# Kernel tuning notes

Measured on AMD Instinct MI355X. Metric: run time of the kernel, lower is better.

The kernel has to match this reference:

```python
"""Hybrid bidirectional encoder trunk (DEPTH post-norm DeepNorm layers) applied with shared weights to two request groups.

Each layer: x <- LN(alpha*x + Mixer(x)); x <- LN(alpha*x + ExpertChoiceMoE(x)).
Mixer: one combined input projection whose columns feed three parallel token mixers
(A: 2-D neighbourhood attention with learned 2-D relative bias, B: LongNet dilated
sliding-window attention with rotary, C: bidirectional gated DeltaNet with centred short
convolution), each projected to D_MODEL, merged with per-channel sigmoid gates computed
from the input, then one output projection.
Inputs: x_prompt (BATCH, SEQ, D_MODEL), x_sample (DEC_BATCH, DEC_SEQ, D_MODEL), weights.
Outputs: (y_prompt (BATCH, SEQ, D_MODEL), y_sample (DEC_BATCH, DEC_SEQ, D_MODEL)).
"""
import math
import jax, jax.numpy as jnp
from jax import lax
import numpy as np

D_MODEL = 1024
BATCH = 16
SEQ = 4096
DEPTH = 2
DEC_BATCH = 1
DEC_SEQ = 16384

HEAD_DIM = 64
H_NA = 4
H_DIL = 6
H_GDN = 6
W_NA = H_NA * HEAD_DIM
W_DIL = H_DIL * HEAD_DIM
W_GDN = H_GDN * HEAD_DIM
GRID_W = 64
NA_KH = 8
NA_KW = 16
NA_QB = 16
NA_BAND = 32
DIL_PATTERN = ((128, 1), (512, 4), (2048, 16))
DIL_HPG = H_DIL // len(DIL_PATTERN)
BAND_Q = 64
ROPE_THETA = 10000.0
GDN_CHUNK = 64
CONV_K = 5
N_EXPERTS = 16
D_EXPERT = 2048
EC_FACTOR = 2
N_BRANCH = 3
D_IN = 3 * W_NA + 3 * W_DIL + 4 * W_GDN + 4 * H_GDN + N_BRANCH * D_MODEL
DN_ALPHA = (2 * DEPTH) ** 0.25
DN_BETA = (8 * DEPTH) ** -0.25
LN_EPS = 1e-5
NORM_EPS = 1e-6


def layer_norm(x, g, b):
    xf = x.astype(jnp.float32)
    mu = jnp.mean(xf, axis=-1, keepdims=True)
    var = jnp.mean(jnp.square(xf - mu), axis=-1, keepdims=True)
    return ((xf - mu) * lax.rsqrt(var + LN_EPS) * g + b).astype(x.dtype)


def rope(x, pos):
    half = x.shape[-1] // 2
    inv = ROPE_THETA ** (-jnp.arange(half, dtype=jnp.float32) / half)
    ang = pos.astype(jnp.float32)[:, None] * inv[None, :]
    cos, sin = jnp.cos(ang)[:, None, :], jnp.sin(ang)[:, None, :]
    x1, x2 = x[..., :half], x[..., half:]
    return jnp.concatenate([x1 * cos - x2 * sin, x1 * sin + x2 * cos], axis=-1)


def neighbourhood_attention(q, k, v, rpb):
    b, s, h, dh = q.shape
    rows = s // GRID_W
    kh = min(NA_KH, rows)
    n_cb = GRID_W // NA_QB
    r = jnp.arange(rows)
    row_idx = jnp.clip(r - kh // 2, 0, rows - kh)[:, None] + jnp.arange(kh)[None, :]
    band_start = jnp.clip(jnp.arange(n_cb) * NA_QB - (NA_BAND - NA_QB) // 2, 0, GRID_W - NA_BAND)
    col_idx = band_start[:, None] + jnp.arange(NA_BAND)[None, :]
    qc = jnp.arange(n_cb)[:, None] * NA_QB + jnp.arange(NA_QB)[None, :]
    win_start = jnp.clip(qc - NA_KW // 2, 0, GRID_W - NA_KW)
    kcol = col_idx[:, None, :]
    col_ok = (kcol >= win_start[:, :, None]) & (kcol < win_start[:, :, None] + NA_KW)
    dr = row_idx - r[:, None] + (NA_KH - 1)
    dc = jnp.clip(kcol - qc[:, :, None], -(NA_KW - 1), NA_KW - 1) + (NA_KW - 1)
    bias = rpb[:, dr[:, None, None, :, None], dc[None, :, :, None, :]]
    qg = q.astype(jnp.float32).reshape(b, rows, n_cb, NA_QB, h, dh) * dh ** -0.5
    kg = k.astype(jnp.float32).reshape(b, rows, GRID_W, h, dh)
    vg = v.astype(jnp.float32).reshape(b, rows, GRID_W, h, dh)
    gi_r, gi_c = row_idx[:, None, :, None], col_idx[None, :, None, :]
    kn = kg[:, gi_r, gi_c]
    vn = vg[:, gi_r, gi_c]
    sc = jnp.einsum('brjqhd,brjiwhd->bhrjqiw', qg, kn) + bias
    sc = jnp.where(col_ok[:, :, None, :], sc, -jnp.inf)
    p = jax.nn.softmax(sc, axis=(-2, -1))
    o = jnp.einsum('bhrjqiw,brjiwhd->brjqhd', p, vn)
    return o.reshape(b, s, h * dh)


def banded_attention(q, k, v, half):
    n, L, h, dh = q.shape
    qb = min(BAND_Q, L)
    nb = -(-L // qb)
    Lp = nb * qb
    width = qb + 2 * half
    qp = jnp.pad(q.astype(jnp.float32), ((0, 0), (0, Lp - L), (0, 0), (0, 0))).reshape(n, nb, qb, h, dh)
    pad_kv = ((0, 0), (half, Lp - L + half), (0, 0), (0, 0))
    kp = jnp.pad(k.astype(jnp.float32), pad_kv)
    vp = jnp.pad(v.astype(jnp.float32), pad_kv)
    starts = jnp.arange(nb) * qb
    kidx = starts[:, None] + jnp.arange(width)[None, :]
    kb = kp[:, kidx]
    vb = vp[:, kidx]
    qpos = starts[:, None] + jnp.arange(qb)[None, :]
    kpos = (kidx - half)[:, None, :]
    valid = (jnp.abs(qpos[:, :, None] - kpos) <= half) & (kpos >= 0) & (kpos < L)
    sc = jnp.einsum('nbqhd,nbkhd->nhbqk', qp, kb) * dh ** -0.5
    sc = jnp.where(valid, sc, -jnp.inf)
    m = jnp.max(sc, axis=-1, keepdims=True)
    p = jnp.exp(sc - m)
    den = jnp.sum(p, axis=-1)
    den_t = jnp.moveaxis(den, 1, -1)
    o = jnp.einsum('nhbqk,nbkhd->nbqhd', p, vb) / den_t[..., None]
    o = o.reshape(n, Lp, h, dh)[:, :L]
    m_t = jnp.moveaxis(m[..., 0], 1, -1).reshape(n, Lp, h)[:, :L]
    return o, m_t, den_t.reshape(n, Lp, h)[:, :L]


def dilated_attention(q, k, v):
    b, s, h, dh = q.shape
    outs, maxes, dens = [], [], []
    for g, (win, dil) in enumerate(DIL_PATTERN):
        lo, hi = g * DIL_HPG, (g + 1) * DIL_HPG
        half = win // (2 * dil)
        L = s // dil

        def to_classes(t):
            t = t[:, :, lo:hi].reshape(b, L, dil, DIL_HPG, dh)
            return jnp.swapaxes(t, 1, 2).reshape(b * dil, L, DIL_HPG, dh)

        def from_classes(t):
            rest = t.shape[2:]
            return jnp.swapaxes(t.reshape(b, dil, L, *rest), 1, 2).reshape(b, s, *rest)

        o, m, den = banded_attention(to_classes(q), to_classes(k), to_classes(v), half)
        outs.append(from_classes(o))
        maxes.append(from_classes(m))
        dens.append(from_classes(den))
    o = jnp.stack(outs)
    m = jnp.stack(maxes)
    den = jnp.stack(dens)
    wgt = den * jnp.exp(m - jnp.max(m, axis=0))
    o = jnp.sum(wgt[..., None] * o, axis=0) / jnp.sum(wgt, axis=0)[..., None]
    return o.reshape(b, s, DIL_HPG * dh)


def centred_depthwise_conv(x, w):
    c = x.shape[-1]
    return lax.conv_general_dilated(x, w[:, None, :].astype(x.dtype), window_strides=(1,),
                                    padding=[(CONV_K // 2, CONV_K // 2)],
                                    dimension_numbers=('NWC', 'WIO', 'NWC'), feature_group_count=c)


def l2_normalize(x):
    return x * lax.rsqrt(jnp.sum(jnp.square(x), axis=-1, keepdims=True) + NORM_EPS)


def gated_delta_chunked(q, k, v, beta, g):
    b, s, h, dk = q.shape
    c = GDN_CHUNK
    n = s // c

    def chunks(t):
        return jnp.moveaxis(t.reshape(b, n, c, h, -1), 3, 1)

    q = chunks(q) * dk ** -0.5
    k = chunks(k)
    v = chunks(v)
    beta = jnp.moveaxis(beta.reshape(b, n, c, h), 3, 1)
    gc = jnp.cumsum(jnp.moveaxis(g.reshape(b, n, c, h), 3, 1), axis=-1)
    incl = jnp.tril(jnp.ones((c, c), bool))
    strict = jnp.tril(jnp.ones((c, c), bool), -1)
    diff = gc[..., :, None] - gc[..., None, :]
    decay = jnp.where(incl, jnp.exp(jnp.where(incl, diff, 0.0)), 0.0)
    kb = k * beta[..., None]
    a_mat = jnp.where(strict, jnp.einsum('bhnid,bhnjd->bhnij', kb, k) * decay, 0.0)
    eye = jnp.eye(c, dtype=a_mat.dtype)
    t_mat = lax.linalg.triangular_solve(a_mat + eye, jnp.broadcast_to(eye, a_mat.shape),
                                        left_side=True, lower=True, unit_diagonal=True)
    w = jnp.einsum('bhnij,bhnjd->bhnid', t_mat, kb * jnp.exp(gc)[..., None])
    u = jnp.einsum('bhnij,bhnjd->bhnid', t_mat, v * beta[..., None])
    intra = jnp.where(incl, jnp.einsum('bhnid,bhnjd->bhnij', q, k) * decay, 0.0)
    q_dec = q * jnp.exp(gc)[..., None]
    k_dec = k * jnp.exp(gc[..., -1:] - gc)[..., None]
    g_last = jnp.exp(gc[..., -1])

    def step(state, inp):
        q_i, k_i, u_i, w_i, intra_i, gl_i = inp
        v_new = u_i - jnp.einsum('bhcd,bhde->bhce', w_i, state)
        o_i = jnp.einsum('bhcd,bhde->bhce', q_i, state) + jnp.einsum('bhij,bhje->bhie', intra_i, v_new)
        state = state * gl_i[..., None, None] + jnp.einsum('bhcd,bhce->bhde', k_i, v_new)
        return state, o_i

    xs = tuple(jnp.moveaxis(t, 2, 0) for t in (q_dec, k_dec, u, w, intra, g_last))
    state0 = jnp.zeros((b, h, dk, v.shape[-1]), q.dtype)
    _, o = lax.scan(step, state0, xs)
    o = jnp.moveaxis(jnp.moveaxis(o, 0, 2), 1, 3)
    return o.reshape(b, s, h, -1)


def gdn_branch(q, k, v, z, b_logit, a_logit, conv_w, a_log, dt_bias, norm_w):
    b, s, _ = q.shape
    qkv = jax.nn.silu(centred_depthwise_conv(jnp.concatenate([q, k, v], axis=-1), conv_w)).astype(jnp.float32)
    q, k, v = jnp.split(qkv, 3, axis=-1)
    q = l2_normalize(q.reshape(b, s, H_GDN, HEAD_DIM))
    k = l2_normalize(k.reshape(b, s, H_GDN, HEAD_DIM))
    v = v.reshape(b, s, H_GDN, HEAD_DIM)
    beta = jax.nn.sigmoid(b_logit.astype(jnp.float32)).reshape(b, s, 2, H_GDN)
    g = -jnp.exp(a_log) * jax.nn.softplus(a_logit.astype(jnp.float32).reshape(b, s, 2, H_GDN) + dt_bias)
    o_fwd = gated_delta_chunked(q, k, v, beta[:, :, 0], g[:, :, 0])
    rev = lambda t: jnp.flip(t, axis=1)
    o_bwd = rev(gated_delta_chunked(rev(q), rev(k), rev(v), rev(beta[:, :, 1]), rev(g[:, :, 1])))
    o = o_fwd + o_bwd
    o = o * lax.rsqrt(jnp.mean(jnp.square(o), axis=-1, keepdims=True) + NORM_EPS) * norm_w
    return o.reshape(b, s, W_GDN) * jax.nn.silu(z.astype(jnp.float32))


def token_mixer(x, w_in, na_rpb, conv_w, a_log, dt_bias, gdn_norm_w, w_br_na, w_br_dil, w_br_gdn, w_out):
    b, s, _ = x.shape
    proj = jnp.einsum('bsd,de->bse', x, w_in)
    sizes = (W_NA,) * 3 + (W_DIL,) * 3 + (W_GDN,) * 4 + (2 * H_GDN, 2 * H_GDN, N_BRANCH * D_MODEL)
    offsets = [int(o) for o in np.cumsum(sizes)[:-1]]
    qa, ka, va, qd, kd, vd, qc, kc, vc, zc, bc, ac, gates = jnp.split(proj, offsets, axis=-1)
    heads = lambda t, h: t.reshape(b, s, h, HEAD_DIM)
    o_na = neighbourhood_attention(heads(qa, H_NA), heads(ka, H_NA), heads(va, H_NA), na_rpb)
    pos = jnp.arange(s)
    o_dil = dilated_attention(rope(heads(qd, H_DIL).astype(jnp.float32), pos),
                              rope(heads(kd, H_DIL).astype(jnp.float32), pos), heads(vd, H_DIL))
    o_gdn = gdn_branch(qc, kc, vc, zc, bc, ac, conv_w, a_log, dt_bias, gdn_norm_w)
    gate = jax.nn.sigmoid(gates.astype(jnp.float32)).reshape(b, s, N_BRANCH, D_MODEL)
    br_na = jnp.einsum('bsw,wd->bsd', o_na.astype(x.dtype), w_br_na)
    br_dil = jnp.einsum('bsw,wd->bsd', o_dil.astype(x.dtype), w_br_dil)
    br_gdn = jnp.einsum('bsw,wd->bsd', o_gdn.astype(x.dtype), w_br_gdn)
    merged = gate[:, :, 0] * br_na + gate[:, :, 1] * br_dil + gate[:, :, 2] * br_gdn
    return jnp.einsum('bsd,de->bse', merged.astype(x.dtype), w_out)


def expert_choice_ffn(x, w_router, w_up, w_gate, w_down):
    b, s, d = x.shape
    n = b * s
    t = x.reshape(n, d)
    aff = jax.nn.softmax(jnp.einsum('nd,de->ne', t, w_router).astype(jnp.float32), axis=-1)
    cap = EC_FACTOR * n // N_EXPERTS
    gate, idx = lax.top_k(aff.T, cap)
    xe = t[idx]
    hid = jax.nn.silu(jnp.einsum('ecd,edf->ecf', xe, w_gate)) * jnp.einsum('ecd,edf->ecf', xe, w_up)
    ye = jnp.einsum('ecf,efd->ecd', hid, w_down) * gate[..., None].astype(x.dtype)
    y = jnp.zeros_like(t).at[idx.reshape(-1)].add(ye.reshape(-1, d))
    return y.reshape(b, s, d)


def trunk(x, w_in, na_rpb, conv_w, a_log, dt_bias, gdn_norm_w, w_br_na, w_br_dil, w_br_gdn, w_out,
          ln1_g, ln1_b, w_router, w_up, w_gate, w_down, ln2_g, ln2_b):
    for l in range(DEPTH):
        mix = token_mixer(x, w_in[l], na_rpb[l], conv_w[l], a_log[l], dt_bias[l], gdn_norm_w[l],
                          w_br_na[l], w_br_dil[l], w_br_gdn[l], w_out[l])
        x = layer_norm(DN_ALPHA * x + mix, ln1_g[l], ln1_b[l])
        ffn = expert_choice_ffn(x, w_router[l], w_up[l], w_gate[l], w_down[l])
        x = layer_norm(DN_ALPHA * x + ffn, ln2_g[l], ln2_b[l])
    return x


def setup_inputs(seed: int = 0) -> dict:
    key = jax.random.key(seed)
    ks = jax.random.split(key, 20)
    f32 = jnp.float32
    nrm = lambda k, shape, scale: jax.random.normal(k, shape, f32) * scale
    w_dil_out = DIL_HPG * HEAD_DIM
    dt = jnp.exp(jax.random.uniform(ks[6], (DEPTH, 2, H_GDN), f32, math.log(1e-3), math.log(1e-1)))
    return {
        'x_prompt': nrm(ks[0], (BATCH, SEQ, D_MODEL), 1.0),
        'x_sample': nrm(ks[1], (DEC_BATCH, DEC_SEQ, D_MODEL), 1.0),
        'w_in': nrm(ks[2], (DEPTH, D_MODEL, D_IN), D_MODEL ** -0.5),
        'na_rpb': nrm(ks[3], (DEPTH, H_NA, 2 * NA_KH - 1, 2 * NA_KW - 1), 0.1),
        'conv_w': nrm(ks[4], (DEPTH, CONV_K, 3 * W_GDN), CONV_K ** -0.5),
        'a_log': jnp.log(jax.random.uniform(ks[5], (DEPTH, 2, H_GDN), f32, 1.0, 16.0)),
        'dt_bias': dt + jnp.log(-jnp.expm1(-dt)),
        'gdn_norm_w': 1.0 + nrm(ks[7], (DEPTH, HEAD_DIM), 0.01),
        'w_br_na': nrm(ks[8], (DEPTH, W_NA, D_MODEL), W_NA ** -0.5 * DN_BETA),
        'w_br_dil': nrm(ks[9], (DEPTH, w_dil_out, D_MODEL), w_dil_out ** -0.5 * DN_BETA),
        'w_br_gdn': nrm(ks[10], (DEPTH, W_GDN, D_MODEL), W_GDN ** -0.5 * DN_BETA),
        'w_out': nrm(ks[11], (DEPTH, D_MODEL, D_MODEL), D_MODEL ** -0.5 * DN_BETA),
        'ln1_g': 1.0 + nrm(ks[12], (DEPTH, D_MODEL), 0.01),
        'ln1_b': nrm(ks[13], (DEPTH, D_MODEL), 0.01),
        'w_router': nrm(ks[14], (DEPTH, D_MODEL, N_EXPERTS), D_MODEL ** -0.5),
        'w_up': nrm(ks[15], (DEPTH, N_EXPERTS, D_MODEL, D_EXPERT), D_MODEL ** -0.5),
        'w_gate': nrm(ks[16], (DEPTH, N_EXPERTS, D_MODEL, D_EXPERT), D_MODEL ** -0.5),
        'w_down': nrm(ks[17], (DEPTH, N_EXPERTS, D_EXPERT, D_MODEL), D_EXPERT ** -0.5 * DN_BETA),
        'ln2_g': 1.0 + nrm(ks[18], (DEPTH, D_MODEL), 0.01),
        'ln2_b': nrm(ks[19], (DEPTH, D_MODEL), 0.01),
    }


def reference(x_prompt, x_sample, w_in, na_rpb, conv_w, a_log, dt_bias, gdn_norm_w, w_br_na, w_br_dil,
              w_br_gdn, w_out, ln1_g, ln1_b, w_router, w_up, w_gate, w_down, ln2_g, ln2_b):
    y_prompt = trunk(x_prompt, w_in, na_rpb, conv_w, a_log, dt_bias, gdn_norm_w, w_br_na, w_br_dil, w_br_gdn,
                     w_out, ln1_g, ln1_b, w_router, w_up, w_gate, w_down, ln2_g, ln2_b)
    y_sample = trunk(x_sample, w_in, na_rpb, conv_w, a_log, dt_bias, gdn_norm_w, w_br_na, w_br_dil, w_br_gdn,
                     w_out, ln1_g, ln1_b, w_router, w_up, w_gate, w_down, ln2_g, ln2_b)
    return (y_prompt, y_sample)
```

## Files before the change

### kernel.hip

```cpp
#include <hip/hip_runtime.h>
#include <stdint.h>
#include <stdio.h>

#define LAS __attribute__((address_space(3)))
#define DI __device__ __forceinline__
typedef unsigned short bf16_t;
typedef short bf16x8 __attribute__((ext_vector_type(8)));
typedef float f32x4 __attribute__((ext_vector_type(4)));
typedef float f32x2 __attribute__((ext_vector_type(2)));
typedef float f32x16 __attribute__((ext_vector_type(16)));
typedef unsigned u32x4 __attribute__((ext_vector_type(4)));
typedef unsigned u32x2 __attribute__((ext_vector_type(2)));
typedef __bf16 bf16x2v __attribute__((ext_vector_type(2)));

#ifndef MK_N_LAUNCHES
#define MK_N_LAUNCHES 1
#endif

constexpr int D = 1024, T_ALL = 81920, T_P = 65536, T_S = 16384, SLABMAX = 32768, NSLAB = 3;
constexpr int DIN = 6552, NPROJ = 3584;
constexpr int C_QA = 0, C_KA = 256, C_VA = 512, C_QD = 768, C_KD = 1152, C_VD = 1536, C_QC = 1920, C_KC = 2304, C_VC = 2688, C_ZC = 3072;
constexpr int NE = 16, DE = 2048, CAP_P = 8192, CAP_S = 2048, CAP = CAP_P + CAP_S;
constexpr float ALPHA = 1.41421356237f, LN_EPS = 1e-5f, NORM_EPS = 1e-6f;
constexpr size_t MiB = 1u << 20;
constexpr size_t WS_CTL = 0, WS_WIN = 1 * MiB, WS_WBR = 14 * MiB, WS_WOUT = 16 * MiB, WS_WGU = 18 * MiB, WS_WD = 82 * MiB, WS_XB8 = 114 * MiB, WS_WG8 = 194 * MiB, WS_XB = 210 * MiB;
constexpr size_t WS_AFF = 370 * MiB, WS_SLOT = 375 * MiB, WS_IDX = 380 * MiB, WS_GATEV = 381 * MiB, WS_CS = 382 * MiB, WS_BIG = 386 * MiB, WS_END = 1130 * MiB;
constexpr size_t B_PROJ = 0, B_GATES = 224 * MiB, B_BA = 416 * MiB, B_ONA = 420 * MiB, B_ODIL = 436 * MiB, B_OGDN = 452 * MiB, B_DILP = 476 * MiB, B_DILM = 500 * MiB, B_GSCR = 502 * MiB, B_MERGEF = 502 * MiB, B_MERGED = 630 * MiB;
constexpr size_t B_XY0 = 0, B_XY1 = 160 * MiB, B_HID = 320 * MiB;
constexpr int GSTRIDE = 41216;
constexpr int LDS_BYTES = 147456;
constexpr int LDS_MISC = 145408;

DI unsigned pk2(float lo, float hi) { f32x2 v = {lo, hi}; bf16x2v b = __builtin_convertvector(v, bf16x2v); return __builtin_bit_cast(unsigned, b); }
DI unsigned pk4_fp8(float a, float b, float c, float d) {
    int w = __builtin_amdgcn_cvt_pk_fp8_f32(a, b, 0, false); w = __builtin_amdgcn_cvt_pk_fp8_f32(c, d, w, true); return (unsigned)w; }
DI float bflo(unsigned u) { return __uint_as_float(u << 16); }
DI float bfhi(unsigned u) { return __uint_as_float(u & 0xffff0000u); }
DI float frcp(float x) { return __builtin_amdgcn_rcpf(x); }
DI float frsq(float x) { return __builtin_amdgcn_rsqf(x); }
DI float sigmoidf_(float x) { return frcp(1.0f + __expf(-x)); }
DI float siluf_(float x) { return x * frcp(1.0f + __expf(-x)); }
DI float wave_sum(float v) {
#pragma unroll
    for (int o = 1; o < 64; o <<= 1) v += __shfl_xor(v, o);
    return v;
}
#define MFMA32(a, b, c) __builtin_amdgcn_mfma_f32_32x32x16_bf16((a), (b), (c), 0, 0, 0)
DI int crow(int reg, int h) { return (reg & 3) + 8 * (reg >> 2) + 4 * h; }
DI f32x16 zero16() { f32x16 z; for (int i = 0; i < 16; ++i) z[i] = 0.f; return z; }
template <int S> DI bf16x8 pack8(const f32x16& x) {
    u32x4 p; p[0] = pk2(x[8 * S], x[8 * S + 1]); p[1] = pk2(x[8 * S + 2], x[8 * S + 3]); p[2] = pk2(x[8 * S + 4], x[8 * S + 5]); p[3] = pk2(x[8 * S + 6], x[8 * S + 7]);
    return __builtin_bit_cast(bf16x8, p);
}

namespace pg8 {
constexpr int BM = 256, BK = 64, HALF = 128, HTB = HALF * BK * 2, STAGE_BYTES = 8 * HTB, NXCD = 8, WGM = 8;
__host__ __device__ __forceinline__ int lds_byte(int r, int c) { const int st = (r >> 4) * 2 + (c >> 5), rr = r & 15, cc = c & 31, ob = rr * 64 + cc * 2; return st * 1024 + (ob ^ (((ob >> 9) & 1) << 5)); }
__host__ __device__ __forceinline__ void stage_rc(int b, int& R, int& C) { const int st = b / 1024, sb = b % 1024, swz = sb ^ (((sb >> 9) & 1) << 5); R = (st >> 1) * 16 + swz / 64; C = (st & 1) * 32 + (swz % 64) / 2; }
__host__ __device__ __forceinline__ int perm32(int rho) { const int n = rho >> 4, i = rho & 15; return 8 * (i >> 2) + 4 * n + (i & 3); }
struct Unit { int pm, pn; };
struct Gemm { const bf16_t* A; const bf16_t* Bt; int M, N, K; };
struct StaticOrder {
    int nM, nN, nwg, G, c;
    __device__ void init(int M, int N, int G_, int c_) { nM = M / BM; nN = N / BM; nwg = nM * nN; G = G_; c = c_; }
    __device__ bool next(int i, Unit& u) const {
        const long L = (long)i * G + c; if (L >= nwg) return false;
        int wgid = (int)L; { const int q = nwg / NXCD, r = nwg % NXCD, xcd = wgid % NXCD, off = wgid / NXCD; wgid = (xcd < r ? xcd * (q + 1) : r * (q + 1) + (xcd - r) * q) + off; }
        const int nig = WGM * nN, gid = wgid / nig, fm = gid * WGM, gsz = (nM - fm) < WGM ? (nM - fm) : WGM;
        u.pm = fm + ((wgid % nig) % gsz); u.pn = (wgid % nig) / gsz; return true;
    }
    __device__ __forceinline__ void a_ready(const Unit&) const {}
    __device__ __forceinline__ void done(const Unit&) const {}
};
struct MoeOrder {
    int nMe, nNe, per, total, G, c, xr, xc, rpx, cpx, share;
    __device__ void init(int nE, int nMe_, int nNe_, int G_, int c_) { nMe = nMe_; nNe = nNe_; per = nMe * nNe; total = nE * per; G = G_; c = c_;
        xc = (nNe % 2 == 0 && nNe >= 8) ? 2 : 1; xr = 8 / xc; rpx = nMe / xr; cpx = nNe / xc; share = rpx * cpx; }
    __device__ bool next(int i, Unit& u) const {
        if ((G & 7) == 0 && nMe % xr == 0) {
            const int x = c & 7, q = c >> 3, nq = G >> 3; const long j = (long)i * nq + q; if (j >= (long)(total / 8)) return false;
            const int e = (int)(j / share), r = (int)(j % share); const int pm = (x / xc) * rpx + r % rpx, pn = (x % xc) * cpx + r / rpx;
            u.pm = e * nMe + pm; u.pn = e * nNe + pn; return true;
        }
        const long L = (long)i * G + c; if (L >= total) return false;
        const int e = (int)(L / per), r = (int)(L % per);
        u.pm = e * nMe + r % nMe; u.pn = e * nNe + r / nMe; return true;
    }
    __device__ __forceinline__ void a_ready(const Unit&) const {}
    __device__ __forceinline__ void done(const Unit&) const {}
};

template <class Epi, class Sched>
__device__ __forceinline__ void gemm_phase(LAS unsigned char* lds, const Gemm g, const Sched& S, const Epi& E) {
    int tid = threadIdx.x; asm volatile("" : "+v"(tid));
    const int wid = __builtin_amdgcn_readfirstlane(tid >> 6), lane = tid & 63, wr = wid >> 2, wc = wid & 3, fr = lane & 15, fq = lane >> 4;
    int Kv = g.K; asm volatile("" : "+s"(Kv));
    const int K = Kv, nt = K / BK;
    unsigned voffA[2], voffB[2];
#pragma unroll
    for (int i = 0; i < 2; ++i) { int R, C; stage_rc(tid * 16 + i * 8192, R, C); const int Rb = Epi::PERM ? ((R & ~31) + perm32(R & 31)) : R;
        voffA[i] = (unsigned)(R * K + C) * 2u; voffB[i] = (unsigned)(Rb * K + C) * 2u; }
    const size_t kstep = (size_t)(BK * 2);
    const size_t hstep = (size_t)HALF * K * 2;
    const size_t tstep = 2 * hstep;
    const unsigned ldsw = (unsigned)wid * 1024u;
    const int aoff = lds_byte(wr * 64 + fr, fq * 8), boff = lds_byte(wc * 32 + fr, fq * 8);
#define PG8_SA(b, h) (((b) * 2 + (h)) * HTB)
#define PG8_SB(b, h) ((4 + (b) * 2 + (h)) * HTB)
#define PG8_STAGE(bufoff, gbase, voff) do { _Pragma("unroll") for (int _i = 0; _i < 2; ++_i) \
        __builtin_amdgcn_global_load_lds((const unsigned*)((const char*)(gbase) + (voff)[_i]), (LAS unsigned*)(lds + (bufoff) + ldsw + _i * 8192), 16, 0, 0); } while (0)
#define PG8_LD8(p) __builtin_shufflevector(*(const LAS v4i_*)(p), *(const LAS v4i_*)((p) + 1024), 0, 1, 2, 3, 4, 5, 6, 7)
#define PG8_LDA(dst, b, h) do { _Pragma("unroll") for (int m = 0; m < 4; ++m) { if constexpr (Epi::FP8) dst##8[m] = PG8_LD8(lds + PG8_SA(b, h) + aoff + m * 2048); \
        else { _Pragma("unroll") for (int k = 0; k < 2; ++k) dst[m][k] = *(const LAS bf16x8*)(lds + PG8_SA(b, h) + aoff + m * 2048 + k * 1024); } } } while (0)
#define PG8_LDB(dst, b, h) do { _Pragma("unroll") for (int n = 0; n < 2; ++n) { if constexpr (Epi::FP8) dst##8[n] = PG8_LD8(lds + PG8_SB(b, h) + boff + n * 2048); \
        else { _Pragma("unroll") for (int k = 0; k < 2; ++k) dst[n][k] = *(const LAS bf16x8*)(lds + PG8_SB(b, h) + boff + n * 2048 + k * 1024); } } } while (0)
#define PG8_MMA(ai, bj, At, Bt) do { __builtin_amdgcn_s_setprio(1); _Pragma("unroll") for (int m = 0; m < 4; ++m) _Pragma("unroll") for (int n = 0; n < 2; ++n) { \
        if constexpr (Epi::FP8) asm volatile("v_mfma_scale_f32_16x16x128_f8f6f4 %0, %1, %2, %0, %3, %3 op_sel_hi:[0,0,0]" : "+v"(acc[ai][bj][m][n]) : "v"(Bt##8[n]), "v"(At##8[m]), "v"(fp8_unit_scale));   \
        else { _Pragma("unroll") for (int k = 0; k < 2; ++k) acc[ai][bj][m][n] = __builtin_amdgcn_mfma_f32_16x16x32_bf16(Bt[n][k], At[m][k], acc[ai][bj][m][n], 0, 0, 0); } } \
        __builtin_amdgcn_s_setprio(0); } while (0)
#define PG8_WAIT_V(n) asm volatile("s_waitcnt vmcnt(" #n ")" ::: "memory")
#define PG8_WAIT_L(n) asm volatile("s_waitcnt lgkmcnt(" #n ")" ::: "memory")
#define PG8_BAR __builtin_amdgcn_s_barrier()
#define PG8_SCHED __builtin_amdgcn_sched_barrier(0)
    Unit cur, nxt; int ui = 0;
    if (!S.next(0, cur)) return;
    f32x4 acc[2][2][4][2];
#pragma unroll
    for (int a = 0; a < 2; ++a)
#pragma unroll
        for (int b = 0; b < 2; ++b)
#pragma unroll
            for (int m = 0; m < 4; ++m)
#pragma unroll
                for (int n = 0; n < 2; ++n) acc[a][b][m][n] = (f32x4){0.f, 0.f, 0.f, 0.f};
    typedef int v4i_ __attribute__((ext_vector_type(4))); typedef int v8i_ __attribute__((ext_vector_type(8)));
    bf16x8 At[4][2], B0[2][2], B1[2][2]; v8i_ At8[4], B08[2], B18[2];
    int fp8_unit_scale = 0x7F7F7F7F; asm volatile("" : "+v"(fp8_unit_scale));
    const char* cA = (const char*)g.A + (size_t)cur.pm * tstep; const char* cB = (const char*)g.Bt + (size_t)cur.pn * tstep;
    S.a_ready(cur);
    PG8_STAGE(PG8_SB(0, 0), cB, voffB); PG8_STAGE(PG8_SA(0, 0), cA, voffA); PG8_STAGE(PG8_SB(0, 1), cB + hstep, voffB); PG8_STAGE(PG8_SA(0, 1), cA + hstep, voffA);
    if (wr == 1) PG8_BAR;
    PG8_WAIT_V(4); PG8_BAR;
    PG8_STAGE(PG8_SB(1, 0), cB + kstep, voffB); PG8_STAGE(PG8_SA(1, 0), cA + kstep, voffA); PG8_STAGE(PG8_SB(1, 1), cB + hstep + kstep, voffB);
    PG8_WAIT_V(6); PG8_BAR;
    for (;;) {
        const bool has_next = S.next(ui + 1, nxt);
        const char* nA = has_next ? (const char*)g.A + (size_t)nxt.pm * tstep : cA; const char* nB = has_next ? (const char*)g.Bt + (size_t)nxt.pn * tstep : cB;
        for (int t = 0; t < nt; t += 2) {
            const bool last = (t == nt - 2);
            const char* a1 = cA + (size_t)(t + 1) * kstep;
            const char* a2 = last ? nA : cA + (size_t)(t + 2) * kstep; const char* b2 = last ? nB : cB + (size_t)(t + 2) * kstep;
            const char* a3 = a2 + kstep; const char* b3 = b2 + kstep;
            if (last && has_next) S.a_ready(nxt);
            if constexpr (Epi::SEG) { if (t == 4 || t == 6) { int tz = tid; asm volatile("" : "+v"(tz)); const int wz = __builtin_amdgcn_readfirstlane(tz >> 6), lz = tz & 63; E.mid(acc, cur, t == 4 ? 0 : 1, wz >> 2, wz & 3, lz & 15, lz >> 4); } }
            PG8_LDB(B0, 0, 0); PG8_SCHED; PG8_LDA(At, 0, 0); PG8_STAGE(PG8_SA(1, 1), a1 + hstep, voffA);
            PG8_WAIT_L(8); PG8_BAR; PG8_WAIT_L(0); PG8_MMA(0, 0, At, B0); PG8_BAR; PG8_SCHED;
            PG8_LDB(B1, 0, 1); PG8_STAGE(PG8_SB(0, 0), b2, voffB);
            PG8_BAR; PG8_WAIT_L(0); PG8_MMA(0, 1, At, B1); PG8_BAR;
            PG8_LDA(At, 0, 1); PG8_STAGE(PG8_SA(0, 0), a2, voffA);
            PG8_BAR; PG8_WAIT_L(0); PG8_MMA(1, 0, At, B0); PG8_BAR; PG8_SCHED;
            PG8_STAGE(PG8_SB(0, 1), b2 + hstep, voffB);
            PG8_WAIT_V(6); PG8_BAR; PG8_MMA(1, 1, At, B1); PG8_BAR;
            PG8_LDB(B0, 1, 0); PG8_SCHED; PG8_LDA(At, 1, 0); PG8_STAGE(PG8_SA(0, 1), a2 + hstep, voffA);
            PG8_WAIT_L(8); PG8_BAR; PG8_WAIT_L(0); PG8_MMA(0, 0, At, B0); PG8_BAR; PG8_SCHED;
            PG8_LDB(B1, 1, 1); PG8_STAGE(PG8_SB(1, 0), b3, voffB);
            PG8_BAR; PG8_WAIT_L(0); PG8_MMA(0, 1, At, B1); PG8_BAR;
            PG8_LDA(At, 1, 1); PG8_STAGE(PG8_SA(1, 0), a3, voffA);
            PG8_BAR; PG8_WAIT_L(0); PG8_MMA(1, 0, At, B0); PG8_BAR; PG8_SCHED;
            PG8_STAGE(PG8_SB(1, 1), b3 + hstep, voffB);
            PG8_WAIT_V(6); PG8_BAR; PG8_MMA(1, 1, At, B1); PG8_BAR;
        }
        if constexpr (Epi::FP8) asm volatile("s_nop 15\n\ts_nop 15\n\ts_nop 15" ::: "memory");
        { int tz = tid; asm volatile("" : "+v"(tz)); const int wz = __builtin_amdgcn_readfirstlane(tz >> 6), lz = tz & 63;
          E(acc, cur, wz >> 2, wz & 3, lz & 15, lz >> 4); } S.done(cur);
        if (!has_next) break;
#pragma unroll
        for (int a = 0; a < 2; ++a)
#pragma unroll
            for (int b = 0; b < 2; ++b)
#pragma unroll
                for (int m = 0; m < 4; ++m)
#pragma unroll
                    for (int n = 0; n < 2; ++n) acc[a][b][m][n] = (f32x4){0.f, 0.f, 0.f, 0.f};
        cur = nxt; cA = nA; cB = nB; ++ui;
    }
    PG8_WAIT_V(0);
    if (wr == 0) PG8_BAR;
    PG8_BAR;
#undef PG8_SA
#undef PG8_SB
#undef PG8_STAGE
#undef PG8_LDA
#undef PG8_LD8
#undef PG8_LDB
#undef PG8_MMA
#undef PG8_WAIT_V
#undef PG8_WAIT_L
#undef PG8_BAR
#undef PG8_SCHED
}

struct EpiInProj {
    static constexpr bool PERM = true, SEG = false, FP8 = false;
    bf16_t* O; float* BA;
    __device__ __forceinline__ void operator()(const f32x4 (&acc)[2][2][4][2], const Unit& u, int wr, int wc, int fr, int fq) const {
        const int row0 = u.pm * BM + wr * 64 + fr, col0 = u.pn * BM + wc * 32 + 8 * fq;
        const bool sig = false, ba = (u.pn == 13) && (wc == 0) && (fq < 3);
#pragma unroll
        for (int ai = 0; ai < 2; ++ai)
#pragma unroll
            for (int m = 0; m < 4; ++m) { int row = row0 + ai * HALF + m * 16; asm volatile("" : "+v"(row)); bf16_t* rowp = O + (size_t)row * NPROJ + col0;
#pragma unroll
                for (int bj = 0; bj < 2; ++bj) { f32x4 v0 = acc[ai][bj][m][0], v1 = acc[ai][bj][m][1];
                    if (sig) {
#pragma unroll
                        for (int j = 0; j < 4; ++j) { v0[j] = sigmoidf_(v0[j]); v1[j] = sigmoidf_(v1[j]); } }
                    u32x4 w; w.x = pk2(v0[0], v0[1]); w.y = pk2(v0[2], v0[3]); w.z = pk2(v1[0], v1[1]); w.w = pk2(v1[2], v1[3]);
                    *(u32x4*)(rowp + bj * HALF) = w;
                    if (bj == 1 && ba) { float* bp = BA + (size_t)row * 32 + 8 * fq; *(f32x4*)bp = v0; *(f32x4*)(bp + 4) = v1; } } }
    }
};
struct EpiGates {
    static constexpr bool PERM = true, SEG = false, FP8 = true;
    u32x4* G;
    __device__ __forceinline__ void operator()(const f32x4 (&acc)[2][2][4][2], const Unit& u, int wr, int wc, int fr, int fq) const {
#pragma unroll
        for (int ai = 0; ai < 2; ++ai)
#pragma unroll
            for (int m = 0; m < 4; ++m) {
                unsigned boff = (unsigned)(((u.pm * 12 + u.pn) * (16 * 512) + ((wr * 4 + wc) * 64 + fq * 16 + fr)) * 16 + ((ai * 4 + m) * 2) * 8192); asm volatile("" : "+v"(boff));
#pragma unroll
                for (int bj = 0; bj < 2; ++bj) { f32x4 v0 = acc[ai][bj][m][0] * 0.03125f, v1 = acc[ai][bj][m][1] * 0.03125f;
#pragma unroll
                    for (int j = 0; j < 4; ++j) { v0[j] = sigmoidf_(v0[j]); v1[j] = sigmoidf_(v1[j]); }
                    u32x4 w; w.x = pk2(v0[0], v0[1]); w.y = pk2(v0[2], v0[3]); w.z = pk2(v1[0], v1[1]); w.w = pk2(v1[2], v1[3]);
                    *(u32x4*)((unsigned char*)G + (boff + bj * 8192)) = w; }
                asm volatile("" ::: "memory"); }
    }
};
struct EpiGateCat {
    static constexpr bool PERM = true, SEG = true, FP8 = false;
    const u32x4* GT; bf16_t* MB;
    __device__ __forceinline__ void mid(f32x4 (&acc)[2][2][4][2], const Unit& u, int seg, int wr, int wc, int fr, int fq) const {
#pragma unroll
        for (int ai = 0; ai < 2; ++ai) {
            int toff = (wr * 4 + wc) * 64 + fq * 16 + fr; asm volatile("" : "+v"(toff));
            const u32x4* ga = GT + ((size_t)u.pm * 12 + seg * 4 + u.pn) * (16 * 512) + toff; const u32x4* gb = ga + (size_t)4 * 16 * 512;
            u32x4 A_[4][2], B_[4][2];
#pragma unroll
            for (int m = 0; m < 4; ++m)
#pragma unroll
                for (int bj = 0; bj < 2; ++bj) { A_[m][bj] = ga[((ai * 4 + m) * 2 + bj) * 512]; B_[m][bj] = gb[((ai * 4 + m) * 2 + bj) * 512]; }
#pragma unroll
            for (int m = 0; m < 4; ++m)
#pragma unroll
                for (int bj = 0; bj < 2; ++bj) { const u32x4 a_ = A_[m][bj], b_ = B_[m][bj]; f32x4& v0 = acc[ai][bj][m][0]; f32x4& v1 = acc[ai][bj][m][1];
                    v0[0] *= bflo(a_.x) * frcp(bflo(b_.x)); v0[1] *= bfhi(a_.x) * frcp(bfhi(b_.x)); v0[2] *= bflo(a_.y) * frcp(bflo(b_.y)); v0[3] *= bfhi(a_.y) * frcp(bfhi(b_.y));
                    v1[0] *= bflo(a_.z) * frcp(bflo(b_.z)); v1[1] *= bfhi(a_.z) * frcp(bfhi(b_.z)); v1[2] *= bflo(a_.w) * frcp(bflo(b_.w)); v1[3] *= bfhi(a_.w) * frcp(bfhi(b_.w)); }
            asm volatile("" ::: "memory"); }
    }
    __device__ __forceinline__ void operator()(const f32x4 (&acc)[2][2][4][2], const Unit& u, int wr, int wc, int fr, int fq) const {
        const int row0 = u.pm * BM + wr * 64 + fr, col0 = u.pn * BM + wc * 32 + 8 * fq;
#pragma unroll
        for (int ai = 0; ai < 2; ++ai) {
            int rowb = row0 + ai * HALF; asm volatile("" : "+v"(rowb)); bf16_t* mp0 = MB + (size_t)rowb * D + col0;
            int toff = (wr * 4 + wc) * 64 + fq * 16 + fr; asm volatile("" : "+v"(toff));
            const u32x4* gc = GT + ((size_t)u.pm * 12 + 8 + u.pn) * (16 * 512) + toff;
            u32x4 gw[4][2];
#pragma unroll
            for (int m = 0; m < 4; ++m)
#pragma unroll
                for (int bj = 0; bj < 2; ++bj) gw[m][bj] = gc[((ai * 4 + m) * 2 + bj) * 512];
#pragma unroll
            for (int m = 0; m < 4; ++m)
#pragma unroll
                for (int bj = 0; bj < 2; ++bj) { const u32x4 g_ = gw[m][bj]; const f32x4 v0 = acc[ai][bj][m][0], v1 = acc[ai][bj][m][1]; u32x4 w;
                    w.x = pk2(v0[0] * bflo(g_.x), v0[1] * bfhi(g_.x)); w.y = pk2(v0[2] * bflo(g_.y), v0[3] * bfhi(g_.y)); w.z = pk2(v1[0] * bflo(g_.z), v1[1] * bfhi(g_.z)); w.w = pk2(v1[2] * bflo(g_.w), v1[3] * bfhi(g_.w));
                    *(u32x4*)(mp0 + (size_t)(m * 16) * D + bj * HALF) = w; }
            asm volatile("" ::: "memory"); }
    }
};
struct EpiRes {
    static constexpr bool PERM = true, SEG = false, FP8 = false;
    const bf16_t* XR; bf16_t* H;
    __device__ __forceinline__ void operator()(const f32x4 (&acc)[2][2][4][2], const Unit& u, int wr, int wc, int fr, int fq) const {
        const int row0 = u.pm * BM + wr * 64 + fr, col0 = u.pn * BM + wc * 32 + 8 * fq;
#pragma unroll
        for (int ai = 0; ai < 2; ++ai) {
            int rowb = row0 + ai * HALF; asm volatile("" : "+v"(rowb)); const size_t off0 = (size_t)rowb * D + col0;
            u32x4 xr[4][2];
#pragma unroll
            for (int m = 0; m < 4; ++m)
#pragma unroll
                for (int bj = 0; bj < 2; ++bj) xr[m][bj] = *(const u32x4*)(XR + off0 + (size_t)(m * 16) * D + bj * HALF);
#pragma unroll
            for (int m = 0; m < 4; ++m)
#pragma unroll
                for (int bj = 0; bj < 2; ++bj) { const u32x4 x = xr[m][bj]; const f32x4 v0 = acc[ai][bj][m][0], v1 = acc[ai][bj][m][1]; u32x4 w;
                    w.x = pk2(bflo(x.x) * ALPHA + v0[0], bfhi(x.x) * ALPHA + v0[1]); w.y = pk2(bflo(x.y) * ALPHA + v0[2], bfhi(x.y) * ALPHA + v0[3]);
                    w.z = pk2(bflo(x.z) * ALPHA + v1[0], bfhi(x.z) * ALPHA + v1[1]); w.w = pk2(bflo(x.w) * ALPHA + v1[2], bfhi(x.w) * ALPHA + v1[3]);
                    *(u32x4*)(H + off0 + (size_t)(m * 16) * D + bj * HALF) = w; }
            asm volatile("" ::: "memory"); }
    }
};
struct EpiSwiglu {
    static constexpr bool PERM = true, SEG = false, FP8 = true;
    unsigned char* HID;
    __device__ __forceinline__ void operator()(const f32x4 (&acc)[2][2][4][2], const Unit& u, int wr, int wc, int fr, int fq) const {
        const int row0 = u.pm * BM + wr * 64 + fr, col0 = (u.pn & 15) * 128 + wc * 32 + 8 * fq;
#pragma unroll
        for (int ai = 0; ai < 2; ++ai)
#pragma unroll
            for (int m = 0; m < 4; ++m) { const f32x4 g0 = acc[ai][0][m][0] * 0.03125f, g1 = acc[ai][0][m][1] * 0.03125f, u0 = acc[ai][1][m][0] * 0.03125f, u1 = acc[ai][1][m][1] * 0.03125f;
                f32x4 h0, h1;
#pragma unroll
                for (int j = 0; j < 4; ++j) { h0[j] = siluf_(g0[j]) * u0[j]; h1[j] = siluf_(g1[j]) * u1[j]; }
                u32x2 w; w.x = pk4_fp8(h0[0], h0[1], h0[2], h0[3]); w.y = pk4_fp8(h1[0], h1[1], h1[2], h1[3]);
                int rowi = row0 + ai * HALF + m * 16; asm volatile("" : "+v"(rowi));
                *(u32x2*)(HID + (size_t)rowi * DE + col0) = w; asm volatile("" ::: "memory"); }
    }
};
struct EpiDown {
    static constexpr bool PERM = true, SEG = false, FP8 = true;
    bf16_t* Y; const float* GV;
    __device__ __forceinline__ void operator()(const f32x4 (&acc)[2][2][4][2], const Unit& u, int wr, int wc, int fr, int fq) const {
        const int row0 = u.pm * BM + wr * 64 + fr, col0 = (u.pn & 3) * BM + wc * 32 + 8 * fq;
        float gvs[2][4];
#pragma unroll
        for (int ai = 0; ai < 2; ++ai)
#pragma unroll
            for (int m = 0; m < 4; ++m) gvs[ai][m] = GV[row0 + ai * HALF + m * 16];
#pragma unroll
        for (int ai = 0; ai < 2; ++ai)
#pragma unroll
            for (int m = 0; m < 4; ++m) { int row = row0 + ai * HALF + m * 16; asm volatile("" : "+v"(row)); const float gv = gvs[ai][m] * 0.03125f;
#pragma unroll
                for (int bj = 0; bj < 2; ++bj) { const f32x4 v0 = acc[ai][bj][m][0] * gv, v1 = acc[ai][bj][m][1] * gv;
                    u32x4 w; w.x = pk2(v0[0], v0[1]); w.y = pk2(v0[2], v0[3]); w.z = pk2(v1[0], v1[1]); w.w = pk2(v1[2], v1[3]);
                    *(u32x4*)(Y + (size_t)row * D + col0 + bj * HALF) = w; } }
    }
};
}

#define XB_TMO      128
#define XB_XCNT(j)  (256  + 64 * (j))
#define XB_XSUB(j)  (1280 + 64 * (j))
#define XB_XGEN(j)  (2304 + 64 * (j))
#define XB_TOP      3328
#define XB_TOPGEN   3392
#define XCD_BAR_WORDS 3456
#define XB_SPIN_CAP (1u << 22)
__device__ __forceinline__ unsigned xb_ld(unsigned* p)              { return __hip_atomic_load(p, __ATOMIC_RELAXED, __HIP_MEMORY_SCOPE_AGENT); }
__device__ __forceinline__ unsigned xb_add(unsigned* p, unsigned v) { return __hip_atomic_fetch_add(p, v, __ATOMIC_RELAXED, __HIP_MEMORY_SCOPE_AGENT); }
__device__ __forceinline__ unsigned xb_xcc_id() { return (unsigned)__builtin_amdgcn_s_getreg((3 << 11) | 20) & 0xFu; }
#define XB_SPIN(cond, bar) do { unsigned _sp = 0; while (cond) { __builtin_amdgcn_s_sleep(1); \
    if ((++_sp & 255u) == 0u) { if (xb_ld(&(bar)[XB_TMO])) break; if (_sp > XB_SPIN_CAP) { atomicAdd(&(bar)[XB_TMO], 1u); break; } } } } while (0)
struct XcdBarrier { unsigned* bar; unsigned x; volatile LAS unsigned* st; };
__device__ __forceinline__ XcdBarrier xcd_barrier_post(unsigned* bar, volatile LAS unsigned* st) {
    XcdBarrier b; b.bar = bar; b.x = xb_xcc_id(); b.st = st;
    if (threadIdx.x == 0) (void)xb_add(&bar[XB_XCNT(b.x)], 1u);
    return b;
}
__device__ __forceinline__ void xcd_barrier_complete(unsigned* bar, unsigned x, unsigned& nloc, unsigned& nx) {
    const unsigned G = gridDim.x * gridDim.y * gridDim.z;
    unsigned sum, cnt, mine, sp = 0u;
    for (;;) {
        sum = 0u; cnt = 0u; mine = 0u;
#pragma unroll
        for (unsigned j = 0; j < 16; ++j) { const unsigned c = xb_ld(&bar[XB_XCNT(j)]); sum += c; cnt += (c > 0u) ? 1u : 0u; }
        mine = xb_ld(&bar[XB_XCNT(x)]);
        if (sum == G) break;
        __builtin_amdgcn_s_sleep(1);
        if ((++sp & 255u) == 0u) { if (xb_ld(&bar[XB_TMO])) break; if (sp > XB_SPIN_CAP) { atomicAdd(&bar[XB_TMO], 1u); break; } }
    }
    nloc = mine > 0u ? mine : 1u; nx = cnt > 0u ? cnt : 1u;
}
__device__ __forceinline__ void xcd_barrier(const XcdBarrier& b) {
    asm volatile("s_waitcnt vmcnt(0)" ::: "memory");
    __syncthreads();
    if (threadIdx.x == 0) {
        unsigned* bar = b.bar; asm volatile("" : "+s"(bar));
        __builtin_amdgcn_s_waitcnt(0);
        unsigned nloc = b.st[0], nx = b.st[1];
        if (nloc == 0u) { xcd_barrier_complete(bar, b.x, nloc, nx); b.st[0] = nloc; b.st[1] = nx; }
        const unsigned old = xb_add(&bar[XB_XSUB(b.x)], 1u);
        const unsigned gen = old / nloc;
        if (old + 1u == (gen + 1u) * nloc) {
            __builtin_amdgcn_fence(__ATOMIC_RELEASE, "agent");
            asm volatile("s_waitcnt vmcnt(0)" ::: "memory");
            const unsigned og = xb_add(&bar[XB_TOP], 1u);
            const unsigned tg = og / nx;
            if (og + 1u == (tg + 1u) * nx) xb_add(&bar[XB_TOPGEN], 1u);
            else XB_SPIN(xb_ld(&bar[XB_TOPGEN]) == tg, bar);
            __builtin_amdgcn_fence(__ATOMIC_ACQUIRE, "agent");
            xb_add(&bar[XB_XGEN(b.x)], 1u);
            asm volatile("s_waitcnt vmcnt(0)" ::: "memory");
        } else {
            XB_SPIN(xb_ld(&bar[XB_XGEN(b.x)]) == gen, bar);
            __builtin_amdgcn_fence(__ATOMIC_ACQUIRE, "agent");
            asm volatile("s_waitcnt vmcnt(0)" ::: "memory");
        }
    }
    __syncthreads();
}

struct Args { const float* in[20]; float* out; unsigned char* ws; int ph_lo, ph_hi; };
typedef const __attribute__((address_space(4))) Args* KArgs;
DI KArgs kargs() { KArgs p = (KArgs)__builtin_amdgcn_kernarg_segment_ptr(); asm volatile("" : "+s"(p)); return p; }
struct Ctx {
    float* out; unsigned char* ws;
    int tid, lane, wave, G, bid;
    int layer, slab;
    int nseq, seqlen;
    int stok, sbase;
    int dry;
};
#define WSP(T, off) ((T*)(c.ws + (off)))
#define BIGP(T, off) ((T*)(c.ws + WS_BIG + (off)))

__device__ const float INV_FREQ[32] = {1.000000000e+00f, 7.498942018e-01f, 5.623413324e-01f, 4.216965139e-01f, 3.162277639e-01f, 2.371373773e-01f, 1.778279394e-01f, 1.333521456e-01f, 1.000000015e-01f, 7.498942316e-02f, 5.623413250e-02f, 4.216964915e-02f, 3.162277490e-02f, 2.371373773e-02f, 1.778279431e-02f, 1.333521400e-02f, 9.999999776e-03f, 7.498942316e-03f, 5.623413250e-03f, 4.216964822e-03f, 3.162277630e-03f, 2.371373819e-03f, 1.778279431e-03f, 1.333521446e-03f, 1.000000047e-03f, 7.498941850e-04f, 5.623413017e-04f, 4.216965172e-04f, 3.162277571e-04f, 2.371373703e-04f, 1.778279402e-04f, 1.333521504e-04f};
DI void tr_item(const float* src, long src_ld, int src_col0, int nvalid, int kvalid, bf16_t* dst, long dst_ld, int dst_row0, int k0, LAS float* scr, int lane) {
    float tv[32];
#pragma unroll
    for (int i = 0; i < 32; ++i) { const int kk = 2 * i + (lane >> 5), cc = lane & 31;
        tv[i] = 0.f; if ((k0 + kk) < kvalid && cc < nvalid) tv[i] = src[(size_t)(k0 + kk) * src_ld + src_col0 + cc]; }
#pragma unroll
    for (int i = 0; i < 32; ++i) { const int kk = 2 * i + (lane >> 5), cc = lane & 31; scr[kk * 33 + cc] = tv[i]; }
    asm volatile("s_waitcnt lgkmcnt(0)" ::: "memory");
    const int c8 = lane & 7;
#pragma unroll
    for (int j = 0; j < 4; ++j) { const int n = (lane >> 3) + 8 * j; const LAS float* s = scr + (8 * c8) * 33 + n;
        u32x4 o; o.x = pk2(s[0 * 33], s[1 * 33]); o.y = pk2(s[2 * 33], s[3 * 33]); o.z = pk2(s[4 * 33], s[5 * 33]); o.w = pk2(s[6 * 33], s[7 * 33]);
        *(u32x4*)(dst + (size_t)(dst_row0 + n) * dst_ld + k0 + 8 * c8) = o; }
    asm volatile("s_waitcnt lgkmcnt(0)" ::: "memory");
}
DI void tr_item8(const float* src, long src_ld, int src_col0, int kvalid, unsigned char* dst, long dst_ld, int dst_row0, int k0, float scale, LAS float* scr, int lane) {
    float tv[32];
#pragma unroll
    for (int i = 0; i < 32; ++i) { const int kk = 2 * i + (lane >> 5), cc = lane & 31; tv[i] = 0.f; if ((k0 + kk) < kvalid) tv[i] = src[(size_t)(k0 + kk) * src_ld + src_col0 + cc]; }
#pragma unroll
    for (int i = 0; i < 32; ++i) { const int kk = 2 * i + (lane >> 5), cc = lane & 31; scr[kk * 33 + cc] = tv[i]; }
    asm volatile("s_waitcnt lgkmcnt(0)" ::: "memory");
    const int c8 = lane & 7;
#pragma unroll
    for (int j = 0; j < 4; ++j) { const int n = (lane >> 3) + 8 * j; const LAS float* s = scr + (8 * c8) * 33 + n;
        u32x2 o; o.x = pk4_fp8(s[0 * 33] * scale, s[1 * 33] * scale, s[2 * 33] * scale, s[3 * 33] * scale); o.y = pk4_fp8(s[4 * 33] * scale, s[5 * 33] * scale, s[6 * 33] * scale, s[7 * 33] * scale);
        *(u32x2*)(dst + (size_t)(dst_row0 + n) * dst_ld + k0 + 8 * c8) = o; }
    asm volatile("s_waitcnt lgkmcnt(0)" ::: "memory");
}
DI void phase_weights(KArgs args, LAS unsigned char* lds, const Ctx& c) {
    const int l = c.layer, lane = c.lane;
    LAS float* scr = (LAS float*)(lds + c.wave * 8448);
    const int gw = c.bid * 8 + c.wave, NGW = c.G * 8;
    constexpr int I_IN = 16 * 112 + 16 * 96, I_NA = 4 * 32, I_DIL = 2 * 32, I_GDN = 6 * 32, I_OUT = 16 * 32, I_GU1 = 16 * 128, I_D1 = 32 * 32;
    constexpr int NITEMS = I_IN + I_NA + I_DIL + I_GDN + I_OUT + 16 * I_GU1 + 16 * I_D1;
    for (int it = gw; it < NITEMS; it += NGW) {
        int r = it;
        const float* src; long sld; int sc0, nv = 32, kv; bf16_t* dst; long dld; int dr0, k0;
        if (r < 16 * 112) { const int kb = r / 112, nb = r % 112, n0 = 32 * nb; src = args->in[2] + (size_t)l * D * DIN; sld = DIN; kv = D;
            sc0 = n0; nv = 3480 - n0; if (nv < 0) { nv = 0; sc0 = 0; } if (nv > 32) nv = 32;
            dst = WSP(bf16_t, WS_WIN); dld = D; dr0 = n0; k0 = 64 * kb; }
        else if (r < I_IN) { const int q = r - 16 * 112, kb = q / 96, nb = q % 96;
            tr_item8(args->in[2] + (size_t)l * D * DIN, DIN, 3480 + 32 * nb, D, WSP(unsigned char, WS_WG8), D, 32 * nb, 64 * kb, 32.0f, scr, lane); continue; }
        else if ((r -= I_IN) < I_NA) { const int kb = r / 32, nb = r % 32; src = args->in[8] + (size_t)l * 256 * D; sld = D; sc0 = 32 * nb; kv = 256; dst = WSP(bf16_t, WS_WBR); dld = 768; dr0 = 32 * nb; k0 = 64 * kb; }
        else if ((r -= I_NA) < I_DIL) { const int kb = r / 32, nb = r % 32; src = args->in[9] + (size_t)l * 128 * D; sld = D; sc0 = 32 * nb; kv = 128; dst = WSP(bf16_t, WS_WBR) + 256; dld = 768; dr0 = 32 * nb; k0 = 64 * kb; }
        else if ((r -= I_DIL) < I_GDN) { const int kb = r / 32, nb = r % 32; src = args->in[10] + (size_t)l * 384 * D; sld = D; sc0 = 32 * nb; kv = 384; dst = WSP(bf16_t, WS_WBR) + 384; dld = 768; dr0 = 32 * nb; k0 = 64 * kb; }
        else if ((r -= I_GDN) < I_OUT) { const int kb = r / 32, nb = r % 32; src = args->in[11] + (size_t)l * D * D; sld = D; sc0 = 32 * nb; kv = D; dst = WSP(bf16_t, WS_WOUT); dld = D; dr0 = 32 * nb; k0 = 64 * kb; }
        else if ((r -= I_OUT) < 16 * I_GU1) { const int e = r / I_GU1, q = r % I_GU1, kb = q / 128, nb = q % 128, n0 = 32 * nb, j = n0 >> 8, rr = n0 & 255;
            tr_item8((rr < 128 ? args->in[16] : args->in[15]) + ((size_t)l * NE + e) * D * DE, DE, 128 * j + (rr & 127), D, WSP(unsigned char, WS_WGU) + (size_t)e * 4096 * D, D, n0, 64 * kb, 32.0f, scr, lane); continue; }
        else { r -= 16 * I_GU1; const int e = r / I_D1, q = r % I_D1, kb = q / 32, nb = q % 32;
            tr_item8(args->in[17] + ((size_t)l * NE + e) * DE * D, D, 32 * nb, DE, WSP(unsigned char, WS_WD) + (size_t)e * D * DE, DE, 32 * nb, 64 * kb, 32.0f, scr, lane); continue; }
        tr_item(src, sld, sc0, nv, kv, dst, dld, dr0, k0, scr, lane);
    }
    if (l == 0) {
        for (int t = gw; t < T_ALL; t += NGW) {
            const float* xr = (t < T_P) ? args->in[0] + (size_t)t * D : args->in[1] + (size_t)(t - T_P) * D;
            bf16_t* o = WSP(bf16_t, WS_XB) + (size_t)t * D;
#pragma unroll
            for (int j = 0; j < 4; ++j) { const f32x4 v = *(const f32x4*)(xr + 4 * lane + 256 * j); u32x2 w; w.x = pk2(v[0], v[1]); w.y = pk2(v[2], v[3]); *(u32x2*)(o + 4 * lane + 256 * j) = w;
                *(unsigned*)(WSP(unsigned char, WS_XB8) + (size_t)t * D + 4 * lane + 256 * j) = pk4_fp8(v[0], v[1], v[2], v[3]); }
        }
        float* cs = WSP(float, WS_CS);
        for (int i = c.bid * 512 + c.tid; i < 16384 * 32; i += c.G * 512) { const int pos = i >> 5, k = i & 31;
            const float inv = INV_FREQ[k];
            const float ang = (float)pos * inv;
            cs[pos * 64 + k] = cosf(ang); cs[pos * 64 + 32 + k] = sinf(ang); }
    }
}

constexpr int TLD = 72, TILEB = 64 * TLD * 2;
DI int tsw(int row) { return ((row >> 4) & 3) << 3; }
template <bool SA = false, bool SB = false> DI f32x16 mm_tile(const LAS bf16_t* A, const LAS bf16_t* Bt, int m0, int n0, int lane) {
    f32x16 acc = zero16(); const int r = lane & 31, hh = lane >> 5; const int sa = SA ? tsw(m0 + r) : 0, sb = SB ? tsw(n0 + r) : 0;
#pragma unroll
    for (int ks = 0; ks < 4; ++ks) { const bf16x8 a = *(const LAS bf16x8*)(A + (m0 + r) * TLD + ((16 * ks + 8 * hh) ^ sa)); const bf16x8 b = *(const LAS bf16x8*)(Bt + (n0 + r) * TLD + ((16 * ks + 8 * hh) ^ sb)); acc = MFMA32(a, b, acc); }
    return acc;
}

constexpr int PI_P0 = 0, PI_P1 = 9216, PI_INTRA = 18432, PI_AM = 27648, PI_TT = 45056, PI_TD0 = 54272, PI_TD1 = 60416, PI_PM = 65024, PI_VEC = 71168, PI_BYTES = 72704;
constexpr int PI_WT = PI_AM, PI_UT = PI_TD0;
DI void gdn_prep_pair(KArgs args, LAS unsigned char* L0, const Ctx& c, int pu) {
    int tid = c.tid; asm volatile("" : "+v"(tid)); const int lane = tid & 63, wave = __builtin_amdgcn_readfirstlane(tid >> 6), l = c.layer;
    const int dir = wave >> 2, wg = wave & 3, tg = tid & 255, head = pu % 6, gch = pu / 6, inst = (gch * 6 + head) * 2 + dir;
    const int cps = c.seqlen >> 6, seq = gch / cps, n = gch % cps;
    const bf16_t* PROJ = BIGP(bf16_t, B_PROJ); const float* BA = BIGP(float, B_BA);
    unsigned char* G = BIGP(unsigned char, B_GSCR) + (size_t)inst * GSTRIDE;
    LAS unsigned char* L = L0 + dir * PI_BYTES;
    LAS bf16_t* P0 = (LAS bf16_t*)(L + PI_P0); LAS bf16_t* P1 = (LAS bf16_t*)(L + PI_P1); LAS bf16_t* INTRA = (LAS bf16_t*)(L + PI_INTRA);
    LAS float* AM = (LAS float*)(L + PI_AM); LAS bf16_t* TT = (LAS bf16_t*)(L + PI_TT);
    LAS float* TD0 = (LAS float*)(L + PI_TD0); LAS float* TD1 = (LAS float*)(L + PI_TD1); LAS float* PM = (LAS float*)(L + PI_PM);
    LAS float* GV = (LAS float*)(L + PI_VEC); LAS float* BV = GV + 64; LAS float* GC = GV + 128;
    LAS bf16_t* WT = (LAS bf16_t*)(L + PI_WT); LAS bf16_t* UT = (LAS bf16_t*)(L + PI_UT);
    const int ia = tg >> 3, p = tg & 7;
    LAS float* XQ = (LAS float*)(L0 + PI_AM);
    LAS float* XK = (LAS float*)(L0 + PI_TT);
    LAS float* XV = (LAS float*)(L0 + PI_BYTES + PI_AM);
    {   float q1[8], k1[8], v1[8];
#pragma unroll
        for (int j = 0; j < 8; ++j) { q1[j] = 0.f; k1[j] = 0.f; v1[j] = 0.f; }
        const float* cw = args->in[4] + (size_t)l * 5 * 1152 + 64 * head + 8 * p;
        const int tr = ia + 32 * dir;
        u32x4 rqa[5], rka[5], rva[5];
#pragma unroll
        for (int tp = 0; tp < 5; ++tp) { const int pp = n * 64 + tr + tp - 2, ppc = pp < 0 ? 0 : (pp >= c.seqlen ? c.seqlen - 1 : pp);
            const bf16_t* rp = PROJ + (size_t)(seq * c.seqlen + ppc) * NPROJ + 64 * head + 8 * p;
            rqa[tp] = *(const u32x4*)(rp + C_QC); rka[tp] = *(const u32x4*)(rp + C_KC); rva[tp] = *(const u32x4*)(rp + C_VC); }
#pragma unroll
        for (int tp = 0; tp < 5; ++tp) { const float* w = cw + tp * 1152;
            const f32x4 wq0 = *(const f32x4*)w, wq1 = *(const f32x4*)(w + 4), wk0 = *(const f32x4*)(w + 384), wk1 = *(const f32x4*)(w + 388), wv0 = *(const f32x4*)(w + 768), wv1 = *(const f32x4*)(w + 772);
            const int pp = n * 64 + tr + tp - 2; const bool inr = (pp >= 0 && pp < c.seqlen);
            { u32x4 rq = rqa[tp], rk = rka[tp], rv = rva[tp];
                if (!inr) { rq = (u32x4){0u, 0u, 0u, 0u}; rk = rq; rv = rq; }
#pragma unroll
                for (int j = 0; j < 4; ++j) { const float a0 = (j < 2) ? wq0[2 * j] : wq1[2 * j - 4], a1 = (j < 2) ? wq0[2 * j + 1] : wq1[2 * j - 3];
                    const float b0 = (j < 2) ? wk0[2 * j] : wk1[2 * j - 4], b1 = (j < 2) ? wk0[2 * j + 1] : wk1[2 * j - 3];
                    const float c0 = (j < 2) ? wv0[2 * j] : wv1[2 * j - 4], c1 = (j < 2) ? wv0[2 * j + 1] : wv1[2 * j - 3];
                    q1[2 * j] += a0 * bflo(rq[j]); q1[2 * j + 1] += a1 * bfhi(rq[j]);
                    k1[2 * j] += b0 * bflo(rk[j]); k1[2 * j + 1] += b1 * bfhi(rk[j]);
                    v1[2 * j] += c0 * bflo(rv[j]); v1[2 * j + 1] += c1 * bfhi(rv[j]); } } }
        float sq = 0.f, sk = 0.f;
#pragma unroll
        for (int j = 0; j < 8; ++j) { q1[j] = siluf_(q1[j]); k1[j] = siluf_(k1[j]); v1[j] = siluf_(v1[j]); sq += q1[j] * q1[j]; sk += k1[j] * k1[j]; }
        sq += __shfl_xor(sq, 1); sq += __shfl_xor(sq, 2); sq += __shfl_xor(sq, 4);
        sk += __shfl_xor(sk, 1); sk += __shfl_xor(sk, 2); sk += __shfl_xor(sk, 4);
        const float rq_ = 0.125f * frsq(sq + NORM_EPS), rk_ = frsq(sk + NORM_EPS);
        f32x4 o0, o1;
        o0[0] = q1[0] * rq_; o0[1] = q1[1] * rq_; o0[2] = q1[2] * rq_; o0[3] = q1[3] * rq_; o1[0] = q1[4] * rq_; o1[1] = q1[5] * rq_; o1[2] = q1[6] * rq_; o1[3] = q1[7] * rq_;
        *(LAS f32x4*)(XQ + tr * 64 + 8 * p) = o0; *(LAS f32x4*)(XQ + tr * 64 + 8 * p + 4) = o1;
        o0[0] = k1[0] * rk_; o0[1] = k1[1] * rk_; o0[2] = k1[2] * rk_; o0[3] = k1[3] * rk_; o1[0] = k1[4] * rk_; o1[1] = k1[5] * rk_; o1[2] = k1[6] * rk_; o1[3] = k1[7] * rk_;
        *(LAS f32x4*)(XK + tr * 64 + 8 * p) = o0; *(LAS f32x4*)(XK + tr * 64 + 8 * p + 4) = o1;
        o0[0] = v1[0]; o0[1] = v1[1]; o0[2] = v1[2]; o0[3] = v1[3]; o1[0] = v1[4]; o1[1] = v1[5]; o1[2] = v1[6]; o1[3] = v1[7];
        *(LAS f32x4*)(XV + tr * 64 + 8 * p) = o0; *(LAS f32x4*)(XV + tr * 64 + 8 * p + 4) = o1; }
#pragma unroll
    for (int h2 = 0; h2 < 2; ++h2) {
        if (p == 0) { const int i = ia + 32 * h2, tokl = dir ? 63 - i : i; const float* bar = BA + (size_t)(seq * c.seqlen + n * 64 + tokl) * 32;
            const float bl = bar[dir * 6 + head], al = bar[12 + dir * 6 + head];
            const float xx = al + args->in[6][l * 12 + dir * 6 + head];
            const float sp = xx > 20.f ? xx : log1pf(expf(xx));
            GV[i] = -expf(args->in[5][l * 12 + dir * 6 + head]) * sp; BV[i] = sigmoidf_(bl); } }
    __syncthreads();
    float q[2][8], k[2][8], v[2][8];
#pragma unroll
    for (int h2 = 0; h2 < 2; ++h2) { const int i = ia + 32 * h2, tokl = dir ? 63 - i : i;
        const f32x4 a0 = *(const LAS f32x4*)(XQ + tokl * 64 + 8 * p), a1 = *(const LAS f32x4*)(XQ + tokl * 64 + 8 * p + 4), b0 = *(const LAS f32x4*)(XK + tokl * 64 + 8 * p), b1 = *(const LAS f32x4*)(XK + tokl * 64 + 8 * p + 4),
                    c0 = *(const LAS f32x4*)(XV + tokl * 64 + 8 * p), c1 = *(const LAS f32x4*)(XV + tokl * 64 + 8 * p + 4);
#pragma unroll
        for (int j = 0; j < 4; ++j) { q[h2][j] = a0[j]; q[h2][4 + j] = a1[j]; k[h2][j] = b0[j]; k[h2][4 + j] = b1[j]; v[h2][j] = c0[j]; v[h2][4 + j] = c1[j]; } }
    float gcl_;
    { float x = GV[lane];
#pragma unroll
        for (int o = 1; o < 64; o <<= 1) { const float y = __shfl_up(x, o); if (lane >= o) x += y; }
        if (wg == 0) GC[lane] = x;
        gcl_ = x; }
    const float gc0 = __shfl(gcl_, ia), gc1 = __shfl(gcl_, ia + 32), gcl = __shfl(gcl_, 63);
#pragma unroll
    for (int h2 = 0; h2 < 2; ++h2) { const int i = ia + 32 * h2; u32x4 wq, wk;
#pragma unroll
        for (int j = 0; j < 4; ++j) { wq[j] = pk2(q[h2][2 * j], q[h2][2 * j + 1]); wk[j] = pk2(k[h2][2 * j], k[h2][2 * j + 1]); }
        *(LAS u32x4*)(P0 + i * TLD + 8 * p) = wq; *(LAS u32x4*)(P1 + i * TLD + 8 * p) = wk; }
    __syncthreads();
    { const int mat = wg >> 1, mt = wg & 1, hh = lane >> 5;
#pragma unroll
        for (int nt = 0; nt < 2; ++nt) { const int jc = 32 * nt + (lane & 31);
            const f32x16 a = mm_tile(mat ? P0 : P1, P1, 32 * mt, 32 * nt, lane);
            const float gj = GC[jc];
#pragma unroll
            for (int r = 0; r < 16; ++r) { const int ii = 32 * mt + crow(r, hh); const float gi = GC[ii];
                if (mat == 0) AM[ii * 68 + jc] = (jc < ii) ? BV[ii] * a[r] * __expf(gi - gj) : 0.f;
                else INTRA[ii * TLD + jc] = (bf16_t)(pk2((jc <= ii) ? a[r] * __expf(gi - gj) : 0.f, 0.f) & 0xffffu); } } }
    __syncthreads();
    if (wg == dir) {
        const int b = lane >> 5, cidx = lane & 31; float t[32];
#pragma unroll
        for (int ii = 0; ii < 32; ++ii) t[ii] = (ii == cidx) ? 1.f : 0.f;
        const LAS float* Ab = AM + (32 * b) * 68 + 32 * b;
#pragma unroll
        for (int ii = 1; ii < 32; ++ii) { float acc = 0.f;
#pragma unroll
            for (int j4 = 0; j4 < ii; j4 += 4) { const f32x4 a4 = *(const LAS f32x4*)(Ab + ii * 68 + j4);
                acc += a4[0] * t[j4]; acc += a4[1] * t[j4 + 1]; acc += a4[2] * t[j4 + 2]; acc += a4[3] * t[j4 + 3]; }
            t[ii] -= acc; }
        LAS float* td = b ? TD1 : TD0; const int tds = b ? 36 : 48;
#pragma unroll
        for (int ii = 0; ii < 32; ++ii) { td[ii * tds + cidx] = t[ii]; TT[(32 * b + ii) * TLD + 32 * b + cidx] = (bf16_t)(pk2(t[ii], 0.f) & 0xffffu); }
    }
#pragma unroll
    for (int h2 = 0; h2 < 2; ++h2) { const int i = ia + 32 * h2; const float be = BV[i], eg = __expf(h2 ? gc1 : gc0);
#pragma unroll
        for (int j = 0; j < 8; ++j) { const int d = 8 * p + j, o_ = d * TLD + (i ^ tsw(d)); P0[o_] = (bf16_t)(pk2(k[h2][j] * be * eg, 0.f) & 0xffffu); P1[o_] = (bf16_t)(pk2(v[h2][j] * be, 0.f) & 0xffffu); } }
    { unsigned zz; asm volatile("v_mov_b32 %0, 0" : "=v"(zz)); u32x2 z; z.x = zz; z.y = zz; *(LAS u32x2*)(TT + (tg >> 3) * TLD + 32 + 4 * (tg & 7)) = z; }
    __syncthreads();
    { const int qi = wg >> 1, qj = wg & 1, r16 = lane & 15, g4 = lane >> 4; f32x4 pc = {0.f, 0.f, 0.f, 0.f};
#pragma unroll
        for (int kk = 0; kk < 8; ++kk) pc = __builtin_amdgcn_mfma_f32_16x16x4f32(AM[(32 + 16 * qi + r16) * 68 + 4 * kk + g4], TD0[(4 * kk + g4) * 48 + 16 * qj + r16], pc, 0, 0, 0);
#pragma unroll
        for (int r = 0; r < 4; ++r) PM[(16 * qi + 4 * g4 + r) * 48 + 16 * qj + r16] = pc[r]; }
    __syncthreads();
    { const int qi = wg >> 1, qj = wg & 1, r16 = lane & 15, g4 = lane >> 4; f32x4 pc = {0.f, 0.f, 0.f, 0.f};
#pragma unroll
        for (int kk = 0; kk < 8; ++kk) pc = __builtin_amdgcn_mfma_f32_16x16x4f32(TD1[(16 * qi + r16) * 36 + 4 * kk + g4], PM[(4 * kk + g4) * 48 + 16 * qj + r16], pc, 0, 0, 0);
#pragma unroll
        for (int r = 0; r < 4; ++r) TT[(32 + 16 * qi + 4 * g4 + r) * TLD + 16 * qj + r16] = (bf16_t)(pk2(-pc[r], 0.f) & 0xffffu); }
    __syncthreads();
    { const int which = wg >> 1, mt = wg & 1, hh = lane >> 5;
#pragma unroll
        for (int nt = 0; nt < 2; ++nt) { const int dc = 32 * nt + (lane & 31);
            const f32x16 a = mm_tile<false, true>(TT, which ? P1 : P0, 32 * mt, 32 * nt, lane);
            LAS bf16_t* dst = (which ? UT : WT) + dc * TLD; const int sw = tsw(dc);
#pragma unroll
            for (int g = 0; g < 4; ++g) { u32x2 w; w.x = pk2(a[4 * g], a[4 * g + 1]); w.y = pk2(a[4 * g + 2], a[4 * g + 3]); *(LAS u32x2*)(dst + ((32 * mt + 8 * g + 4 * hh) ^ sw)) = w; } } }
    __syncthreads();
#pragma unroll
    for (int h2 = 0; h2 < 2; ++h2) { const int i = ia + 32 * h2; const float gci = h2 ? gc1 : gc0, eg = __expf(gci), ekd = __expf(gcl - gci); u32x4 wqd;
#pragma unroll
        for (int j = 0; j < 4; ++j) wqd[j] = pk2(q[h2][2 * j] * eg, q[h2][2 * j + 1] * eg);
        *(LAS u32x4*)(P1 + i * TLD + 8 * p) = wqd;
#pragma unroll
        for (int j = 0; j < 8; ++j) { const int d = 8 * p + j; P0[d * TLD + (i ^ tsw(d))] = (bf16_t)(pk2(k[h2][j] * ekd, 0.f) & 0xffffu); } }
    __syncthreads();
    { const int hh = lane >> 5, rr = lane & 31;
        if (wg == 0) {
#pragma unroll
            for (int t4 = 0; t4 < 4; ++t4) { const int mtb = t4 >> 1, nta = t4 & 1; const f32x16 a = mm_tile<true, true>(WT, P0, 32 * mtb, 32 * nta, lane);
                f32x16 na; for (int r = 0; r < 16; ++r) na[r] = -a[r];
                *(bf16x8*)(G + (size_t)((nta * 4 + 2 * mtb) * 64 + lane) * 16) = pack8<0>(na); *(bf16x8*)(G + (size_t)((nta * 4 + 2 * mtb + 1) * 64 + lane) * 16) = pack8<1>(na); }
        } else if (wg == 1) {
#pragma unroll
            for (int t4 = 0; t4 < 4; ++t4) { const int mta = t4 >> 1, nte = t4 & 1; const f32x16 a = mm_tile<true, true>(P0, UT, 32 * mta, 32 * nte, lane);
                bf16x8* dp = (bf16x8*)(G + 8192 + (size_t)((nte * 2 + mta) * 64 + lane) * 32); dp[0] = pack8<0>(a); dp[1] = pack8<1>(a); }
        } else if (wg == 2) {
#pragma unroll
            for (int t4 = 0; t4 < 4; ++t4) { const int mtb = t4 >> 1, nti = t4 & 1; const f32x16 a = mm_tile<true, false>(WT, INTRA, 32 * mtb, 32 * nti, lane);
                f32x16 qe; const LAS bf16_t* qd = P1 + (32 * nti + rr) * TLD + 32 * mtb + 4 * hh;
#pragma unroll
                for (int g = 0; g < 4; ++g) { const u32x2 w = *(const LAS u32x2*)(qd + 8 * g); qe[4 * g] = bflo(w.x) - a[4 * g]; qe[4 * g + 1] = bfhi(w.x) - a[4 * g + 1]; qe[4 * g + 2] = bflo(w.y) - a[4 * g + 2]; qe[4 * g + 3] = bfhi(w.y) - a[4 * g + 3]; }
                *(bf16x8*)(G + 16384 + (size_t)((nti * 4 + 2 * mtb) * 64 + lane) * 16) = pack8<0>(qe); *(bf16x8*)(G + 16384 + (size_t)((nti * 4 + 2 * mtb + 1) * 64 + lane) * 16) = pack8<1>(qe); }
        } else {
#pragma unroll
            for (int t4 = 0; t4 < 4; ++t4) { const int mti = t4 >> 1, nte = t4 & 1; const f32x16 a = mm_tile<false, true>(INTRA, UT, 32 * mti, 32 * nte, lane);
                bf16x8* dp = (bf16x8*)(G + 24576) + (size_t)((nte * 2 + mti) * 2) * 64 + lane; dp[0] = pack8<0>(a); dp[64] = pack8<1>(a); }
            if (lane == 0) *(float*)(G + 40960) = __expf(gcl);
        } }
    __syncthreads();
}

DI void pv_accum(const f32x16 (&acc)[2][2], f32x16 (&o)[2][2], const LAS bf16_t* Vt, int lane) {
    const int r = lane & 31, hh = lane >> 5;
#pragma unroll
    for (int mt = 0; mt < 2; ++mt) {
        {   const bf16x8 p0 = pack8<0>(acc[mt][0]), p1 = pack8<0>(acc[mt][1]);
#pragma unroll
            for (int mo = 0; mo < 2; ++mo) { const LAS bf16_t* s = Vt + (32 * mo + r) * TLD; const int c0 = (32 * mt + 4 * hh) ^ tsw(32 * mo + r);
                const u32x2 lo = *(const LAS u32x2*)(s + c0), hi = *(const LAS u32x2*)(s + (c0 ^ 8)); u32x4 w; w.x = lo.x; w.y = lo.y; w.z = hi.x; w.w = hi.y; const bf16x8 vf = __builtin_bit_cast(bf16x8, w);
                o[mo][0] = MFMA32(vf, p0, o[mo][0]); o[mo][1] = MFMA32(vf, p1, o[mo][1]); } }
        {   const bf16x8 p0 = pack8<1>(acc[mt][0]), p1 = pack8<1>(acc[mt][1]);
#pragma unroll
            for (int mo = 0; mo < 2; ++mo) { const LAS bf16_t* s = Vt + (32 * mo + r) * TLD; const int c0 = (32 * mt + 16 + 4 * hh) ^ tsw(32 * mo + r);
                const u32x2 lo = *(const LAS u32x2*)(s + c0), hi = *(const LAS u32x2*)(s + (c0 ^ 8)); u32x4 w; w.x = lo.x; w.y = lo.y; w.z = hi.x; w.w = hi.y; const bf16x8 vf = __builtin_bit_cast(bf16x8, w);
                o[mo][0] = MFMA32(vf, p0, o[mo][0]); o[mo][1] = MFMA32(vf, p1, o[mo][1]); } }
    }
}
template <class F> DI void stage_vt(LAS bf16_t* Vt, int lane, F vrow) {
#pragma unroll
    for (int it = 0; it < 8; ++it) { const int id = it * 64 + lane, key = id >> 3, part = id & 7;
        const u32x4 w = *(const u32x4*)(vrow(key) + 8 * part);
#pragma unroll
        for (int j = 0; j < 4; ++j) { const int d0 = 8 * part + 2 * j, ks_ = key ^ tsw(d0); Vt[d0 * TLD + ks_] = (bf16_t)(w[j] & 0xffffu); Vt[(d0 + 1) * TLD + ks_] = (bf16_t)(w[j] >> 16); } }
}
DI void write_o_slot(LAS float* SL, const f32x16 (&o)[2][2], int lane) {
    const int r = lane & 31, hh = lane >> 5;
#pragma unroll
    for (int mo = 0; mo < 2; ++mo)
#pragma unroll
        for (int nt = 0; nt < 2; ++nt)
#pragma unroll
            for (int g = 0; g < 4; ++g) { f32x4 v; v[0] = o[mo][nt][4 * g]; v[1] = o[mo][nt][4 * g + 1]; v[2] = o[mo][nt][4 * g + 2]; v[3] = o[mo][nt][4 * g + 3];
                *(LAS f32x4*)(SL + (32 * nt + r) * 68 + 32 * mo + 8 * g + 4 * hh) = v; }
}
DI void add_o_slot(const LAS float* SL, f32x16 (&o)[2][2], int lane) {
    const int r = lane & 31, hh = lane >> 5;
#pragma unroll
    for (int mo = 0; mo < 2; ++mo)
#pragma unroll
        for (int nt = 0; nt < 2; ++nt)
#pragma unroll
            for (int g = 0; g < 4; ++g) { const f32x4 v = *(const LAS f32x4*)(SL + (32 * nt + r) * 68 + 32 * mo + 8 * g + 4 * hh);
                o[mo][nt][4 * g] += v[0]; o[mo][nt][4 * g + 1] += v[1]; o[mo][nt][4 * g + 2] += v[2]; o[mo][nt][4 * g + 3] += v[3]; }
}

constexpr int WAREA = 10240;
DI void osm_update(f32x16 (&acc)[2][2], f32x16 (&o)[2][2], float (&m)[2], float (&l)[2]) {
#pragma unroll
    for (int nt = 0; nt < 2; ++nt) { float mx = -1e30f;
#pragma unroll
        for (int mt = 0; mt < 2; ++mt)
#pragma unroll
            for (int g = 0; g < 16; ++g) mx = fmaxf(mx, acc[mt][nt][g]);
        mx = fmaxf(mx, __shfl_xor(mx, 32));
        const float mn = fmaxf(m[nt], mx), sc = __expf(m[nt] - mn); float sm = 0.f;
#pragma unroll
        for (int mt = 0; mt < 2; ++mt)
#pragma unroll
            for (int g = 0; g < 16; ++g) { const float pz = __expf(acc[mt][nt][g] - mn); acc[mt][nt][g] = pz; sm += pz; }
        sm += __shfl_xor(sm, 32);
        l[nt] = l[nt] * sc + sm; m[nt] = mn;
#pragma unroll
        for (int g = 0; g < 16; ++g) { o[0][nt][g] *= sc; o[1][nt][g] *= sc; } }
}
template <class F> DI void store_o_rows(LAS bf16_t* T, const f32x16 (&o)[2][2], const float (&scale)[2], int lane, F rowp) {
    const int r = lane & 31, hh = lane >> 5;
#pragma unroll
    for (int mo = 0; mo < 2; ++mo)
#pragma unroll
        for (int nt = 0; nt < 2; ++nt)
#pragma unroll
            for (int g = 0; g < 4; ++g) { u32x2 w; w.x = pk2(o[mo][nt][4 * g] * scale[nt], o[mo][nt][4 * g + 1] * scale[nt]); w.y = pk2(o[mo][nt][4 * g + 2] * scale[nt], o[mo][nt][4 * g + 3] * scale[nt]);
                *(LAS u32x2*)(T + (32 * nt + r) * TLD + 32 * mo + 8 * g + 4 * hh) = w; }
    asm volatile("s_waitcnt lgkmcnt(0)" ::: "memory");
#pragma unroll
    for (int it = 0; it < 8; ++it) { const int id = it * 64 + lane, q = id >> 3, part = id & 7; *(u32x4*)(rowp(q) + 8 * part) = *(const LAS u32x4*)(T + q * TLD + 8 * part); }
    asm volatile("s_waitcnt lgkmcnt(0)" ::: "memory");
}
DI void na_wave_unit(KArgs args, LAS unsigned char* L, const Ctx& c, int u, int lane, int wave) {
    const int l = c.layer, head = u & 3, gr = u >> 2, rows = c.seqlen >> 6, seq = gr / rows, r = gr % rows;
    int rs = r - 4; rs = rs < 0 ? 0 : (rs > rows - 8 ? rows - 8 : rs);
    const bf16_t* PROJ = BIGP(bf16_t, B_PROJ);
    const size_t tq0 = (size_t)seq * c.seqlen + (size_t)r * 64;
    LAS bf16_t* Vt = (LAS bf16_t*)(L + wave * WAREA);
    LAS float* BIAS = (LAS float*)(L + wave * WAREA + 9216);
    const int rr = lane & 31, hh = lane >> 5;
#pragma unroll
    for (int w = 0; w < 4; ++w) { const int idx = w * 64 + lane, kw = idx >> 5, dc = idx & 31;
        if (dc < 31) BIAS[idx] = args->in[3][(((size_t)l * 4 + head) * 15 + (rs + kw - r + 7)) * 31 + dc]; }
    bf16x8 qf[2][4];
#pragma unroll
    for (int nt = 0; nt < 2; ++nt)
#pragma unroll
        for (int ks = 0; ks < 4; ++ks) qf[nt][ks] = *(const bf16x8*)(PROJ + (tq0 + 32 * nt + rr) * NPROJ + C_QA + 64 * head + 16 * ks + 8 * hh);
    f32x16 o[2][2]; o[0][0] = zero16(); o[0][1] = zero16(); o[1][0] = zero16(); o[1][1] = zero16();
    float m[2] = {-1e30f, -1e30f}, ls[2] = {0.f, 0.f};
    for (int w = 0; w < 8; ++w) {
        const size_t tk0 = (size_t)seq * c.seqlen + (size_t)(rs + w) * 64;
        asm volatile("s_waitcnt lgkmcnt(0)" ::: "memory");
        stage_vt(Vt, lane, [&](int key) { return PROJ + (tk0 + key) * NPROJ + C_VA + 64 * head; });
        f32x16 acc[2][2]; acc[0][0] = zero16(); acc[0][1] = zero16(); acc[1][0] = zero16(); acc[1][1] = zero16();
#pragma unroll
        for (int mt = 0; mt < 2; ++mt)
#pragma unroll
            for (int ks = 0; ks < 4; ++ks) { const bf16x8 kf = *(const bf16x8*)(PROJ + (tk0 + 32 * mt + rr) * NPROJ + C_KA + 64 * head + 16 * ks + 8 * hh);
                acc[mt][0] = MFMA32(kf, qf[0][ks], acc[mt][0]); acc[mt][1] = MFMA32(kf, qf[1][ks], acc[mt][1]); }
        asm volatile("s_waitcnt lgkmcnt(0)" ::: "memory");
        const LAS float* brow = BIAS + w * 32;
#pragma unroll
        for (int nt = 0; nt < 2; ++nt) { const int qc = 32 * nt + rr; int ws = qc - 8; ws = ws < 0 ? 0 : (ws > 48 ? 48 : ws);
#pragma unroll
            for (int mt = 0; mt < 2; ++mt)
#pragma unroll
                for (int g = 0; g < 16; ++g) { const int kc = 32 * mt + crow(g, hh); const bool ok = (kc >= ws) && (kc < ws + 16);
                    acc[mt][nt][g] = ok ? acc[mt][nt][g] * 0.125f + brow[ok ? (kc - qc + 15) : 0] : -1e30f; } }
        osm_update(acc, o, m, ls);
        pv_accum(acc, o, Vt, lane);
    }
    asm volatile("s_waitcnt lgkmcnt(0)" ::: "memory");
    const float sc[2] = {frcp(ls[0]), frcp(ls[1])};
    store_o_rows(Vt, o, sc, lane, [&](int q) { return BIGP(bf16_t, B_ONA) + (tq0 + q) * 768 + 64 * head; });
}
DI void rope_frag4(bf16x8 (&f)[4], const float* cs, int hh) {
#pragma unroll
    for (int ks = 0; ks < 2; ++ks) { const float* cp = cs + 16 * ks + 8 * hh;
        const f32x4 c0 = *(const f32x4*)cp, c1 = *(const f32x4*)(cp + 4), s0 = *(const f32x4*)(cp + 32), s1 = *(const f32x4*)(cp + 36);
        const u32x4 a = __builtin_bit_cast(u32x4, f[ks]), b = __builtin_bit_cast(u32x4, f[ks + 2]); u32x4 ra, rb;
#pragma unroll
        for (int j = 0; j < 4; ++j) { const float cl = (j < 2) ? c0[2 * j] : c1[2 * j - 4], ch = (j < 2) ? c0[2 * j + 1] : c1[2 * j - 3];
            const float sl = (j < 2) ? s0[2 * j] : s1[2 * j - 4], sh = (j < 2) ? s0[2 * j + 1] : s1[2 * j - 3];
            const float x1l = bflo(a[j]), x1h = bfhi(a[j]), x2l = bflo(b[j]), x2h = bfhi(b[j]);
            ra[j] = pk2(x1l * cl - x2l * sl, x1h * ch - x2h * sh); rb[j] = pk2(x1l * sl + x2l * cl, x1h * sh + x2h * ch); }
        f[ks] = __builtin_bit_cast(bf16x8, ra); f[ks + 2] = __builtin_bit_cast(bf16x8, rb); }
}
DI void dil_wave_unit(KArgs args, LAS unsigned char* L, const Ctx& c, int u, int lane, int wave) {
    const int hd = u & 1, uu = u >> 1, upg = c.stok >> 6, g = uu / upg, v = uu % upg, ups = c.seqlen >> 6, seq = v / ups, wq = v % ups;
    const int dsh = 2 * g, dd = 1 << dsh, nb = ups >> dsh, cls = wq / nb, jb = wq % nb, head = 2 * g + hd;
    const bf16_t* PROJ = BIGP(bf16_t, B_PROJ); const float* CS = WSP(float, WS_CS);
    const size_t sb = (size_t)seq * c.seqlen;
    const int rr = lane & 31, hh = lane >> 5;
    LAS bf16_t* Vt = (LAS bf16_t*)(L + wave * WAREA);
    bf16x8 qf[2][4];
#pragma unroll
    for (int nt = 0; nt < 2; ++nt) { const int pos = cls + dd * (64 * jb + 32 * nt + rr);
#pragma unroll
        for (int ks = 0; ks < 4; ++ks) qf[nt][ks] = *(const bf16x8*)(PROJ + (sb + pos) * NPROJ + C_QD + 64 * head + 16 * ks + 8 * hh);
        rope_frag4(qf[nt], CS + (size_t)pos * 64, hh); }
    f32x16 o[2][2]; o[0][0] = zero16(); o[0][1] = zero16(); o[1][0] = zero16(); o[1][1] = zero16();
    float m[2] = {-1e30f, -1e30f}, ls[2] = {0.f, 0.f};
    for (int kt = 0; kt < 3; ++kt) { const int kj = jb - 1 + kt;
        if (kj < 0 || kj >= nb) continue;
        asm volatile("s_waitcnt lgkmcnt(0)" ::: "memory");
        stage_vt(Vt, lane, [&](int key) { return PROJ + (sb + cls + (size_t)dd * (64 * kj + key)) * NPROJ + C_VD + 64 * head; });
        f32x16 acc[2][2]; acc[0][0] = zero16(); acc[0][1] = zero16(); acc[1][0] = zero16(); acc[1][1] = zero16();
#pragma unroll
        for (int mt = 0; mt < 2; ++mt) { const int pos = cls + dd * (64 * kj + 32 * mt + rr); bf16x8 kf[4];
#pragma unroll
            for (int ks = 0; ks < 4; ++ks) kf[ks] = *(const bf16x8*)(PROJ + (sb + pos) * NPROJ + C_KD + 64 * head + 16 * ks + 8 * hh);
            rope_frag4(kf, CS + (size_t)pos * 64, hh);
#pragma unroll
            for (int ks = 0; ks < 4; ++ks) { acc[mt][0] = MFMA32(kf[ks], qf[0][ks], acc[mt][0]); acc[mt][1] = MFMA32(kf[ks], qf[1][ks], acc[mt][1]); } }
#pragma unroll
        for (int nt = 0; nt < 2; ++nt) { const int qc = 32 * nt + rr;
#pragma unroll
            for (int mt = 0; mt < 2; ++mt)
#pragma unroll
                for (int gg = 0; gg < 16; ++gg) { const int kc = 32 * mt + crow(gg, hh); const bool ok = (kt == 1) || (kt == 0 ? (kc >= qc) : (kc <= qc));
                    acc[mt][nt][gg] = ok ? acc[mt][nt][gg] * 0.125f : -1e30f; } }
        osm_update(acc, o, m, ls);
        pv_accum(acc, o, Vt, lane);
    }
    asm volatile("s_waitcnt lgkmcnt(0)" ::: "memory");
    bf16_t* DP = BIGP(bf16_t, B_DILP); float* DM = BIGP(float, B_DILM);
    const float one[2] = {1.f, 1.f};
    store_o_rows(Vt, o, one, lane, [&](int q) { return DP + ((((size_t)g * SLABMAX + sb + cls + (size_t)dd * (64 * jb + q)) * 2 + hd)) * 64; });
    if (hh == 0) {
#pragma unroll
        for (int nt = 0; nt < 2; ++nt) { const size_t base = (((size_t)g * SLABMAX + sb + cls + (size_t)dd * (64 * jb + 32 * nt + rr)) * 2 + hd); DM[base * 2] = m[nt]; DM[base * 2 + 1] = ls[nt]; } }
}

DI void phase_mix_a(KArgs args, LAS unsigned char* L, const Ctx& c) {
    const int N_PREP = (c.stok >> 6) * 6;
    for (int u = c.bid; u < N_PREP; u += c.G) gdn_prep_pair(args, L, c, u);
}
DI void attn_wave_units(KArgs args, LAS unsigned char* L, const Ctx& c) {
    int tid = c.tid; asm volatile("" : "+v"(tid)); const int lane = tid & 63, wave = __builtin_amdgcn_readfirstlane(tid >> 6);
    const int nch_ = c.stok >> 6, N_NA = nch_ * 4, N_DIL = nch_ * 6;
    unsigned* q = (unsigned*)(c.ws + WS_CTL) + 32768 + 128 * (c.layer * 4 + c.slab);
    for (;;) { unsigned u = 0; if (lane == 0) u = __hip_atomic_fetch_add(q, 1u, __ATOMIC_RELAXED, __HIP_MEMORY_SCOPE_AGENT);
        u = (unsigned)__builtin_amdgcn_readfirstlane((int)u); if (u >= (unsigned)N_NA) break; na_wave_unit(args, L, c, (int)u, lane, wave); }
    int tid2 = c.tid; asm volatile("" : "+v"(tid2)); const int lane2 = tid2 & 63, wave2 = __builtin_amdgcn_readfirstlane(tid2 >> 6);
    for (;;) { unsigned u = 0; if (lane2 == 0) u = __hip_atomic_fetch_add(q + 64, 1u, __ATOMIC_RELAXED, __HIP_MEMORY_SCOPE_AGENT);
        u = (unsigned)__builtin_amdgcn_readfirstlane((int)u); if (u >= (unsigned)N_DIL) break; dil_wave_unit(args, L, c, (int)u, lane2, wave2); }
}

DI void phase_select(KArgs args, LAS unsigned char* L, const Ctx& c, int inst);
DI void phase_scan(KArgs args, LAS unsigned char* L, const Ctx& c) {
    if (c.slab == NSLAB - 1 && c.bid >= 24 && c.bid < 40) { phase_select(args, L, c, c.bid - 24); return; }
    const int nwu = c.nseq * 24, wu = c.bid;
    if (wu < nwu && c.wave == 0) {
        const int lane = c.lane;
        const int chain = wu >> 1, nt = wu & 1, seq = chain / 12, rem = chain % 12, head = rem >> 1, dir = rem & 1;
        const int nch = c.seqlen >> 6, gch0 = seq * nch;
        unsigned char* GS = BIGP(unsigned char, B_GSCR);
        f32x16 S[2]; S[0] = zero16(); S[1] = zero16();
        bf16x8 A[2][2][4]; u32x4 cm[2][2][2];
        const long gstep = (long)(dir ? -1 : 1) * 12 * GSTRIDE;
        const unsigned char* G0 = GS + (size_t)(((gch0 + (dir ? nch - 1 : 0)) * 6 + head) * 2 + dir) * GSTRIDE;
        unsigned char* Gs = (unsigned char*)G0;
        float glv[4];
#pragma unroll
        for (int q = 0; q < 4; ++q) { const int sq = q * 64 + lane; glv[q] = *(const float*)(G0 + (long)(sq < nch ? sq : nch - 1) * gstep + 40960); }
        LAS unsigned char* RING = L + 81920;
        int dslot = 0, rslot = 0, dstage = 0;
#define SCAN_DMA() do { const unsigned char* gp = G0 + (long)(dstage < nch ? dstage : nch - 1) * gstep; LAS unsigned char* sl = RING + dslot * 12288; \
            _Pragma("unroll") for (int j = 0; j < 8; ++j) __builtin_amdgcn_global_load_lds((const unsigned*)(gp + (size_t)(j * 64 + lane) * 16), (LAS unsigned*)(sl + j * 1024), 16, 0, 0); \
            _Pragma("unroll") for (int j = 0; j < 4; ++j) __builtin_amdgcn_global_load_lds((const unsigned*)(gp + 8192 + (size_t)((nt * 2 + (j >> 1)) * 64 + lane) * 32 + (j & 1) * 16), (LAS unsigned*)(sl + 8192 + j * 1024), 16, 0, 0); \
            ++dstage; dslot = dslot == 4 ? 0 : dslot + 1; } while (0)
#define SCAN_LOAD(B) do { const LAS unsigned char* sl = RING + rslot * 12288 + lane * 16; \
            _Pragma("unroll") for (int mt = 0; mt < 2; ++mt) { _Pragma("unroll") for (int ks = 0; ks < 4; ++ks) A[B][mt][ks] = *(const LAS bf16x8*)(sl + (mt * 4 + ks) * 1024); \
                cm[B][mt][0] = *(const LAS u32x4*)(sl + 8192 + (mt * 2) * 1024); cm[B][mt][1] = *(const LAS u32x4*)(sl + 8192 + (mt * 2 + 1) * 1024); } \
            rslot = rslot == 4 ? 0 : rslot + 1; } while (0)
#define SCAN_STEP(B, st) do { const bf16x8 b0 = pack8<0>(S[0]), b1 = pack8<1>(S[0]), b2 = pack8<0>(S[1]), b3 = pack8<1>(S[1]); f32x16 nw[2]; \
            { bf16x8* St = (bf16x8*)(Gs + 32768) + (nt * 4) * 64 + lane; St[0] = b0; St[64] = b1; St[128] = b2; St[192] = b3; }     \
            const int sq_ = (st) >> 6; const float gsel = sq_ == 0 ? glv[0] : (sq_ == 1 ? glv[1] : (sq_ == 2 ? glv[2] : glv[3])); \
            const float glc = __builtin_bit_cast(float, __builtin_amdgcn_readlane(__builtin_bit_cast(int, gsel), (st) & 63)); \
            _Pragma("unroll") for (int mt = 0; mt < 2; ++mt) { \
                _Pragma("unroll") for (int g = 0; g < 8; ++g) { const unsigned wv = (g < 4) ? cm[B][mt][0][g] : cm[B][mt][1][g - 4]; nw[mt][2 * g] = glc * S[mt][2 * g] + bflo(wv); nw[mt][2 * g + 1] = glc * S[mt][2 * g + 1] + bfhi(wv); } \
                nw[mt] = MFMA32(A[B][mt][0], b0, nw[mt]); nw[mt] = MFMA32(A[B][mt][1], b1, nw[mt]); nw[mt] = MFMA32(A[B][mt][2], b2, nw[mt]); nw[mt] = MFMA32(A[B][mt][3], b3, nw[mt]); } \
            S[0] = nw[0]; S[1] = nw[1]; Gs += gstep; } while (0)
        SCAN_DMA(); SCAN_DMA(); SCAN_DMA(); SCAN_DMA(); SCAN_DMA();
        asm volatile("s_waitcnt vmcnt(48)" ::: "memory"); SCAN_LOAD(0);
        asm volatile("s_waitcnt vmcnt(36)" ::: "memory"); SCAN_LOAD(1);
        for (int step = 0; step < nch; step += 2) {
            SCAN_STEP(0, step);     asm volatile("s_waitcnt vmcnt(24)" ::: "memory"); SCAN_LOAD(0); SCAN_DMA();
            SCAN_STEP(1, step + 1); asm volatile("s_waitcnt vmcnt(24)" ::: "memory"); SCAN_LOAD(1); SCAN_DMA();
        }
        asm volatile("s_waitcnt vmcnt(0)" ::: "memory");
#undef SCAN_DMA
#undef SCAN_LOAD
#undef SCAN_STEP
    }
    attn_wave_units(args, L, c);
}

DI void dil_merge(const Ctx& c) {
    { const bf16_t* DP = BIGP(bf16_t, B_DILP); const float* DM = BIGP(float, B_DILM); bf16_t* OD = BIGP(bf16_t, B_ONA) + 256;
        for (int it = c.bid * 512 + c.tid; it < c.stok * 32; it += c.G * 512) { const int tok = it >> 5, part = it & 31;
            u32x4 w = {0u, 0u, 0u, 0u};
            if (part < 16) { const int hd = part >> 3, p = part & 7; float m[3], dn[3];
#pragma unroll
                for (int g = 0; g < 3; ++g) { const size_t b = (((size_t)g * SLABMAX + tok) * 2 + hd); m[g] = DM[b * 2]; dn[g] = DM[b * 2 + 1]; }
                const float M = fmaxf(m[0], fmaxf(m[1], m[2])); float num[8], den = 0.f;
#pragma unroll
                for (int j = 0; j < 8; ++j) num[j] = 0.f;
#pragma unroll
                for (int g = 0; g < 3; ++g) { const float f = __expf(m[g] - M); den += f * dn[g]; const u32x4 a = *(const u32x4*)(DP + (((size_t)g * SLABMAX + tok) * 2 + hd) * 64 + 8 * p);
                    num[0] += f * bflo(a[0]); num[1] += f * bfhi(a[0]); num[2] += f * bflo(a[1]); num[3] += f * bfhi(a[1]); num[4] += f * bflo(a[2]); num[5] += f * bfhi(a[2]); num[6] += f * bflo(a[3]); num[7] += f * bfhi(a[3]); }
                const float inv = frcp(den);
                w.x = pk2(num[0] * inv, num[1] * inv); w.y = pk2(num[2] * inv, num[3] * inv); w.z = pk2(num[4] * inv, num[5] * inv); w.w = pk2(num[6] * inv, num[7] * inv); }
            if (part < 16) *(u32x4*)(OD + (size_t)tok * 768 + 8 * part) = w; } }
}

DI void phase_gdn_out(KArgs args, LAS unsigned char* L, const Ctx& c) {
    dil_merge(c);
    const int lane = c.lane, wave = c.wave, tid = c.tid, l = c.layer;
    const bf16_t* PROJ = BIGP(bf16_t, B_PROJ); unsigned char* GS = BIGP(unsigned char, B_GSCR); bf16_t* OG = BIGP(bf16_t, B_ONA) + 384;
    LAS float* OF = (LAS float*)L;
    for (int u = c.bid; u < (c.stok >> 6) * 6; u += c.G) { const int gch = u / 6, head = u % 6;
        { const int dir = wave >> 2, mt = (wave >> 1) & 1, nt = wave & 1, rr = lane & 31, hh = lane >> 5;
            const unsigned char* G = GS + (size_t)((gch * 6 + head) * 2 + dir) * GSTRIDE;
            const bf16_t* Qe = (const bf16_t*)(G + 16384); const bf16_t* Oct = (const bf16_t*)(G + 24576); const bf16_t* St = (const bf16_t*)(G + 32768);
            f32x16 acc = zero16();
#pragma unroll
            for (int ks = 0; ks < 4; ++ks) { const bf16x8 a = *(const bf16x8*)(Qe + (size_t)((mt * 4 + ks) * 64 + lane) * 8);
                const bf16x8 bw = *((const bf16x8*)St + (nt * 4 + ks) * 64 + lane); acc = MFMA32(a, bw, acc); }
            const int e = 32 * nt + rr;
            const u32x4 oc0 = *((const u32x4*)Oct + ((nt * 2 + mt) * 2) * 64 + lane), oc1 = *((const u32x4*)Oct + ((nt * 2 + mt) * 2 + 1) * 64 + lane);
#pragma unroll
            for (int g = 0; g < 4; ++g) { u32x2 w; w.x = (g == 0) ? oc0.x : (g == 1) ? oc0.z : (g == 2) ? oc1.x : oc1.z; w.y = (g == 0) ? oc0.y : (g == 1) ? oc0.w : (g == 2) ? oc1.y : oc1.w;
                const float v0 = acc[4 * g] + bflo(w.x), v1 = acc[4 * g + 1] + bfhi(w.x), v2 = acc[4 * g + 2] + bflo(w.y), v3 = acc[4 * g + 3] + bfhi(w.y);
                const int i0 = 32 * mt + 8 * g + 4 * hh;
#pragma unroll
                for (int j = 0; j < 4; ++j) { const int ii = i0 + j, tl = dir ? 63 - ii : ii; OF[(dir * 64 + tl) * 68 + e] = (j == 0) ? v0 : (j == 1) ? v1 : (j == 2) ? v2 : v3; } } }
        __syncthreads();
        { const int i = tid >> 3, p = tid & 7; const size_t tok = (size_t)gch * 64 + i;
            const LAS float* a = OF + i * 68 + 8 * p; const LAS float* b = OF + (64 + i) * 68 + 8 * p;
            float ov[8]; float ss = 0.f;
#pragma unroll
            for (int j = 0; j < 8; ++j) { ov[j] = a[j] + b[j]; ss += ov[j] * ov[j]; }
            ss += __shfl_xor(ss, 1); ss += __shfl_xor(ss, 2); ss += __shfl_xor(ss, 4);
            const float rs = frsq(ss * (1.0f / 64.0f) + NORM_EPS);
            const u32x4 zw = *(const u32x4*)(PROJ + tok * NPROJ + C_ZC + 64 * head + 8 * p);
            const float* nw = args->in[7] + l * 64 + 8 * p;
            float r[8];
#pragma unroll
            for (int j = 0; j < 4; ++j) { r[2 * j] = ov[2 * j] * rs * nw[2 * j] * siluf_(bflo(zw[j])); r[2 * j + 1] = ov[2 * j + 1] * rs * nw[2 * j + 1] * siluf_(bfhi(zw[j])); }
            u32x4 w; w.x = pk2(r[0], r[1]); w.y = pk2(r[2], r[3]); w.z = pk2(r[4], r[5]); w.w = pk2(r[6], r[7]);
            *(u32x4*)(OG + tok * 768 + 64 * head + 8 * p) = w; }
        __syncthreads();
    }
}

DI void phase_ln1(KArgs args, LAS unsigned char* L, const Ctx& c) {
    const int lane = c.lane, l = c.layer;
    LAS float* WR = (LAS float*)L;
    { const float* wr = args->in[14] + (size_t)l * D * 16;
        for (int i = c.tid; i < D * 16; i += 512) { const int col = i >> 4, e = i & 15, j = col >> 8, ln = (col >> 2) & 63, q = col & 3; WR[((j * 4 + q) * 64 + ln) * 20 + e] = wr[i]; } }
    __syncthreads();
    const float* g1 = args->in[12] + l * D; const float* b1 = args->in[13] + l * D;
    f32x4 gv[4], bv[4];
#pragma unroll
    for (int j = 0; j < 4; ++j) { gv[j] = *(const f32x4*)(g1 + 4 * lane + 256 * j); bv[j] = *(const f32x4*)(b1 + 4 * lane + 256 * j); }
    float* AFF = WSP(float, WS_AFF); int* SLOT = WSP(int, WS_SLOT); bf16_t* XB = WSP(bf16_t, WS_XB);
    u32x2 nv[4];
    { const int rl0 = c.bid * 8 + c.wave; if (rl0 < c.stok) { const bf16_t* hp = (const bf16_t*)c.out + ((size_t)c.sbase + rl0) * D;
#pragma unroll
        for (int j = 0; j < 4; ++j) nv[j] = *(const u32x2*)(hp + 4 * lane + 256 * j); } }
    for (int rl = c.bid * 8 + c.wave; rl < c.stok; rl += c.G * 8) { const size_t tok = (size_t)c.sbase + rl;
        const bf16_t* hr = (const bf16_t*)c.out + tok * D; f32x4 v[4]; float s = 0.f;
#pragma unroll
        for (int j = 0; j < 4; ++j) { v[j][0] = bflo(nv[j].x); v[j][1] = bfhi(nv[j].x); v[j][2] = bflo(nv[j].y); v[j][3] = bfhi(nv[j].y); s += (v[j][0] + v[j][1]) + (v[j][2] + v[j][3]); }
        if (rl + c.G * 8 < c.stok) { const bf16_t* hp = hr + (size_t)c.G * 8 * D;
#pragma unroll
            for (int j = 0; j < 4; ++j) nv[j] = *(const u32x2*)(hp + 4 * lane + 256 * j); }
        const float mean = wave_sum(s) * (1.0f / D); float s2 = 0.f;
#pragma unroll
        for (int j = 0; j < 4; ++j) { v[j] = v[j] - mean; s2 += (v[j][0] * v[j][0] + v[j][1] * v[j][1]) + (v[j][2] * v[j][2] + v[j][3] * v[j][3]); }
        const float rstd = frsq(wave_sum(s2) * (1.0f / D) + LN_EPS);
        float lg[16];
#pragma unroll
        for (int e = 0; e < 16; ++e) lg[e] = 0.f;
#pragma unroll
        for (int j = 0; j < 4; ++j) { v[j] = v[j] * rstd * gv[j] + bv[j];
            if (!c.dry) { u32x2 w; w.x = pk2(v[j][0], v[j][1]); w.y = pk2(v[j][2], v[j][3]); *(u32x2*)(XB + tok * D + 4 * lane + 256 * j) = w; }
#pragma unroll
            for (int q = 0; q < 4; ++q) { const LAS float* wp = WR + ((j * 4 + q) * 64 + lane) * 20; const float xv = v[j][q];
#pragma unroll
                for (int e4 = 0; e4 < 4; ++e4) { const f32x4 w4 = *(const LAS f32x4*)(wp + 4 * e4); lg[4 * e4] += xv * w4[0]; lg[4 * e4 + 1] += xv * w4[1]; lg[4 * e4 + 2] += xv * w4[2]; lg[4 * e4 + 3] += xv * w4[3]; } }
            asm volatile("" ::: "memory"); }
        float mx = -1e30f;
#pragma unroll
        for (int e = 0; e < 16; ++e) { lg[e] = wave_sum(lg[e]); mx = fmaxf(mx, lg[e]); }
        float den = 0.f;
#pragma unroll
        for (int e = 0; e < 16; ++e) { lg[e] = expf(lg[e] - mx); den += lg[e]; }
        float mine = 0.f;
#pragma unroll
        for (int e = 0; e < 16; ++e) mine = (lane == e) ? lg[e] : mine;
        if (lane < 16 && !c.dry) { AFF[(size_t)lane * T_ALL + tok] = mine / den; SLOT[tok * 16 + lane] = -1; }
    }
}
DI void phase_ln2(KArgs args, LAS unsigned char* L, const Ctx& c) {
    const int lane = c.lane, l = c.layer;
    const float* g2 = args->in[18] + l * D; const float* b2 = args->in[19] + l * D;
    f32x4 gv[4], bv[4];
#pragma unroll
    for (int j = 0; j < 4; ++j) { gv[j] = *(const f32x4*)(g2 + 4 * lane + 256 * j); bv[j] = *(const f32x4*)(b2 + 4 * lane + 256 * j); }
    const int* SLOT = WSP(int, WS_SLOT); bf16_t* XB = WSP(bf16_t, WS_XB);
    u32x2 nv[4]; int nsv = -1;
    { const int t0 = c.bid * 8 + c.wave; if (t0 < T_ALL) { const bf16_t* xp = XB + (size_t)t0 * D; nsv = SLOT[(size_t)t0 * 16 + (lane & 15)];
#pragma unroll
        for (int j = 0; j < 4; ++j) nv[j] = *(const u32x2*)(xp + 4 * lane + 256 * j); } }
    for (int t = c.bid * 8 + c.wave; t < T_ALL; t += c.G * 8) { const size_t tok = (size_t)t;
        float* xr = c.out + tok * D; f32x4 v[4];
#pragma unroll
        for (int j = 0; j < 4; ++j) { v[j][0] = bflo(nv[j].x) * ALPHA; v[j][1] = bfhi(nv[j].x) * ALPHA; v[j][2] = bflo(nv[j].y) * ALPHA; v[j][3] = bfhi(nv[j].y) * ALPHA; }
        const int sv = nsv;
        if (t + c.G * 8 < T_ALL) { const bf16_t* xp = XB + (tok + c.G * 8) * D; nsv = SLOT[(tok + c.G * 8) * 16 + (lane & 15)];
#pragma unroll
            for (int j = 0; j < 4; ++j) nv[j] = *(const u32x2*)(xp + 4 * lane + 256 * j); }
#pragma unroll
        for (int e = 0; e < 16; ++e) { const int s = __builtin_amdgcn_readlane(sv, e);
            if (s >= 0) { const bf16_t* yr = BIGP(bf16_t, (e < 8 ? B_XY0 : B_XY1)) + ((size_t)(e & 7) * CAP + s) * D;
#pragma unroll
                for (int j = 0; j < 4; ++j) { const u32x2 w = *(const u32x2*)(yr + 4 * lane + 256 * j); v[j][0] += bflo(w.x); v[j][1] += bfhi(w.x); v[j][2] += bflo(w.y); v[j][3] += bfhi(w.y); } } }
        float s = 0.f;
#pragma unroll
        for (int j = 0; j < 4; ++j) s += (v[j][0] + v[j][1]) + (v[j][2] + v[j][3]);
        const float mean = wave_sum(s) * (1.0f / D); float s2 = 0.f;
#pragma unroll
        for (int j = 0; j < 4; ++j) { v[j] = v[j] - mean; s2 += (v[j][0] * v[j][0] + v[j][1] * v[j][1]) + (v[j][2] * v[j][2] + v[j][3] * v[j][3]); }
        const float rstd = frsq(wave_sum(s2) * (1.0f / D) + LN_EPS);
#pragma unroll
        for (int j = 0; j < 4; ++j) { v[j] = v[j] * rstd * gv[j] + bv[j];
            if (!c.dry) {
                if (l == 1) *(f32x4*)(xr + 4 * lane + 256 * j) = v[j];
                else { u32x2 w; w.x = pk2(v[j][0], v[j][1]); w.y = pk2(v[j][2], v[j][3]); *(u32x2*)(XB + tok * D + 4 * lane + 256 * j) = w;
                    *(unsigned*)(WSP(unsigned char, WS_XB8) + tok * D + 4 * lane + 256 * j) = pk4_fp8(v[j][0], v[j][1], v[j][2], v[j][3]); } } }
    }
}

DI int block_excl_scan(int v, LAS int* tmp, int tid, int& total) {
    const int lane = tid & 63, wave = tid >> 6; int x = v;
#pragma unroll
    for (int o = 1; o < 64; o <<= 1) { const int y = __shfl_up(x, o); if (lane >= o) x += y; }
    __syncthreads();
    if (lane == 63) tmp[wave] = x;
    __syncthreads();
    int base = 0, tot = 0;
#pragma unroll
    for (int w = 0; w < 8; ++w) { const int tw = tmp[w]; if (w < wave) base += tw; tot += tw; }
    total = tot;
    return base + x - v;
}
DI void phase_select(KArgs args, LAS unsigned char* L, const Ctx& c, int inst) {
    if (inst < 0 || inst >= 32) return;
    const int tid = c.tid, grp = inst >> 4, e = inst & 15;
    const int n = grp ? T_S : T_P, t0 = grp ? T_P : 0, C = n >> 3, slot0 = grp ? CAP_P : 0;
    const unsigned* v = (const unsigned*)(WSP(float, WS_AFF) + (size_t)e * T_ALL + t0);
    LAS unsigned* hist = (LAS unsigned*)L; LAS int* sh = (LAS int*)(L + 8192); LAS int* tmp = (LAS int*)(L + 8192 + 64);
    unsigned prefix = 0u; int kk = C;
    for (int pass = 0; pass < 3; ++pass) {
        const int shift = pass == 0 ? 21 : (pass == 1 ? 10 : 0); const unsigned bmask = pass == 2 ? 1023u : 2047u;
        const unsigned mhi = pass == 0 ? 0u : (pass == 1 ? 0xFFE00000u : 0xFFFFFC00u);
        { unsigned zz; asm volatile("v_mov_b32 %0, 0" : "=v"(zz)); u32x4 z4; z4.x = zz; z4.y = zz; z4.z = zz; z4.w = zz; *(LAS u32x4*)(hist + 4 * tid) = z4; }
        __syncthreads();
        for (int i = tid * 4; i < n; i += 512 * 16) {
            u32x4 x4[4];
#pragma unroll
            for (int k = 0; k < 4; ++k) x4[k] = *(const u32x4*)(v + i + k * 2048);
#pragma unroll
            for (int k = 0; k < 4; ++k)
#pragma unroll
                for (int j = 0; j < 4; ++j) { const unsigned x = x4[k][j]; if ((x & mhi) == prefix) __hip_atomic_fetch_add(&hist[(x >> shift) & bmask], 1u, __ATOMIC_RELAXED, __HIP_MEMORY_SCOPE_WORKGROUP); } }
        __syncthreads();
        {
            const u32x4 hv = *(const LAS u32x4*)(hist + 2044 - 4 * tid); int tot;
            int cum = block_excl_scan((int)(hv[0] + hv[1] + hv[2] + hv[3]), tmp, tid, tot);
            const int c1 = cum + (int)hv.w, c2 = c1 + (int)hv.z, c3 = c2 + (int)hv.y, c4 = c3 + (int)hv.x;
            if (cum < kk && kk <= c4) { const int j = kk <= c1 ? 0 : (kk <= c2 ? 1 : (kk <= c3 ? 2 : 3)); const int cb = kk <= c1 ? cum : (kk <= c2 ? c1 : (kk <= c3 ? c2 : c3));
                sh[0] = 2047 - 4 * tid - j; sh[1] = kk - cb; } }
        __syncthreads();
        prefix |= ((unsigned)sh[0]) << shift; kk = sh[1];
        __syncthreads();
    }
    const unsigned thr = prefix;
    const int per = n >> 9, i0 = tid * per;
    int ngt = 0, ntie = 0;
    for (int i = 0; i < per; i += 4) { const u32x4 x = *(const u32x4*)(v + i0 + i);
#pragma unroll
        for (int j = 0; j < 4; ++j) { ngt += (x[j] > thr); ntie += (x[j] == thr); } }
    int tot;
    const int tie_base = block_excl_scan(ntie, tmp, tid, tot);
    int take = kk - tie_base; take = take < 0 ? 0 : (take > ntie ? ntie : take);
    int pos = block_excl_scan(ngt + take, tmp, tid, tot);
    int* IDX = WSP(int, WS_IDX) + e * CAP + slot0;
    int tr = 0;
    for (int i = 0; i < per; i += 4) { const u32x4 x = *(const u32x4*)(v + i0 + i);
#pragma unroll
        for (int j = 0; j < 4; ++j) { bool s = x[j] > thr; if (x[j] == thr) { s = tr < take; ++tr; } if (s) { IDX[pos] = t0 + i0 + i + j; ++pos; } } }
}
DI void phase_gather(KArgs args, LAS unsigned char* L, const Ctx& c) {
    const int lane = c.lane; const int* IDX = WSP(int, WS_IDX); const bf16_t* XB = WSP(bf16_t, WS_XB);
    float* GATEV = WSP(float, WS_GATEV); int* SLOT = WSP(int, WS_SLOT); const float* AFF = WSP(float, WS_AFF);
    for (int row0 = (c.bid * 8 + c.wave) * 4; row0 < NE * CAP; row0 += c.G * 8 * 4) {
        const int e = row0 / CAP, s0 = row0 % CAP; int t[4]; u32x4 a[4], b[4];
#pragma unroll
        for (int k = 0; k < 4; ++k) t[k] = IDX[row0 + k];
#pragma unroll
        for (int k = 0; k < 4; ++k) { const u32x4* src = (const u32x4*)(XB + (size_t)t[k] * D) + 2 * lane; a[k] = src[0]; b[k] = src[1]; }
        u32x4* dst = (u32x4*)(BIGP(unsigned char, (e < 8 ? B_XY0 : B_XY1)) + ((size_t)(e & 7) * CAP + s0) * D);
#pragma unroll
        for (int k = 0; k < 4; ++k) { u32x4 w;
            w.x = pk4_fp8(bflo(a[k].x), bfhi(a[k].x), bflo(a[k].y), bfhi(a[k].y)); w.y = pk4_fp8(bflo(a[k].z), bfhi(a[k].z), bflo(a[k].w), bfhi(a[k].w));
            w.z = pk4_fp8(bflo(b[k].x), bfhi(b[k].x), bflo(b[k].y), bfhi(b[k].y)); w.w = pk4_fp8(bflo(b[k].z), bfhi(b[k].z), bflo(b[k].w), bfhi(b[k].w));
            dst[k * 64 + lane] = w; }
        if (lane < 4) { const int tt = (lane == 0) ? t[0] : (lane == 1) ? t[1] : (lane == 2) ? t[2] : t[3]; SLOT[(size_t)tt * 16 + e] = s0 + lane; GATEV[row0 + lane] = AFF[(size_t)e * T_ALL + tt]; } }
}

__global__ void __launch_bounds__(512, 2) fwd_kernel(Args args) {
    extern __shared__ __attribute__((aligned(16))) unsigned char lds_raw[];
    LAS unsigned char* L = (LAS unsigned char*)lds_raw;
    Ctx c;
    c.out = args.out; c.ws = args.ws;
    c.tid = threadIdx.x; c.lane = c.tid & 63; c.wave = __builtin_amdgcn_readfirstlane(c.tid >> 6); c.G = gridDim.x; c.bid = blockIdx.x;
    c.layer = 0; c.slab = 0; c.nseq = 8; c.seqlen = 4096; c.stok = 32768; c.sbase = 0; c.dry = 0;
    const int lo = args.ph_lo, hi = args.ph_hi;
    volatile LAS unsigned* MISC = (volatile LAS unsigned*)(L + LDS_MISC);
    if (c.tid < 4) MISC[c.tid] = 0u;
    __syncthreads();
    XcdBarrier bar; bar.bar = (unsigned*)(c.ws + WS_CTL) + 1024; bar.x = 0; bar.st = MISC;
    if (hi - lo > 1) bar = xcd_barrier_post((unsigned*)(c.ws + WS_CTL) + 1024, MISC);
    int pc = 0;
#ifndef PHMASK
#define PHMASK 0xFFFF
#endif
#define PHON(k) (((PHMASK) >> (k)) & 1)
#ifndef REPMASK
#define REPMASK 0x0
#endif
#define PH_BEGIN(k) if (PHON(k) && pc >= lo && pc < hi) { { int tz = threadIdx.x; asm volatile("" : "+v"(tz)); c.tid = tz; c.lane = tz & 63; c.wave = __builtin_amdgcn_readfirstlane(tz >> 6); } KArgs ka = kargs(); c.ws = ka->ws; c.out = ka->out; { int b_ = blockIdx.x, g_ = gridDim.x; asm volatile("" : "+s"(b_), "+s"(g_)); c.bid = b_; c.G = g_; } for (int rep_ = 0; rep_ < (((REPMASK) >> (k)) & 1) + 1; ++rep_) { if (rep_) __syncthreads(); c.dry = (rep_ + 1 < (((REPMASK) >> (k)) & 1) + 1);
#ifndef BARREP
#define BARREP 0
#endif
#define PH_END   } if (pc + 1 < hi) { xcd_barrier(bar); if (BARREP) { xcd_barrier(bar); xcd_barrier(bar); } } else { asm volatile("s_waitcnt vmcnt(0)" ::: "memory"); __syncthreads(); } } ++pc;

    for (int layer = 0; layer < 2; ++layer) {
        c.layer = layer;
        PH_BEGIN(0) phase_weights(ka, L, c); PH_END
        for (int slab = 0; slab < NSLAB; ++slab) {
            c.slab = slab; c.nseq = slab < 2 ? 8 : 1; c.seqlen = slab < 2 ? 4096 : 16384; c.stok = slab < 2 ? 32768 : 16384; c.sbase = slab * 32768; const int stok = c.stok; const size_t sbase = (size_t)c.sbase;
            PH_BEGIN(1) {
                const int swp = (c.bid >> 2) & 1;
                for (int k2 = 0; k2 < 2; ++k2) {
                  if ((k2 ^ swp) == 0) { pg8::Gemm g{WSP(bf16_t, WS_XB) + sbase * D, WSP(bf16_t, WS_WIN), stok, 3584, D}; pg8::StaticOrder S; S.init(stok, 3584, c.G, c.bid);
                    pg8::EpiInProj E{BIGP(bf16_t, B_PROJ), BIGP(float, B_BA)};
                    pg8::gemm_phase<pg8::EpiInProj, pg8::StaticOrder>(L, g, S, E); }
                  else { pg8::Gemm g{(const bf16_t*)(WSP(unsigned char, WS_XB8) + sbase * D), (const bf16_t*)WSP(unsigned char, WS_WG8), stok, 3072, D / 2}; pg8::StaticOrder S; S.init(stok, 3072, c.G, c.bid);
                    pg8::EpiGates E{BIGP(u32x4, B_GATES)};
                    pg8::gemm_phase<pg8::EpiGates, pg8::StaticOrder>(L, g, S, E); } } } PH_END
            PH_BEGIN(2) phase_mix_a(ka, L, c); PH_END
            PH_BEGIN(3) phase_scan(ka, L, c); PH_END
            PH_BEGIN(4) phase_gdn_out(ka, L, c); PH_END
            PH_BEGIN(5) {
                pg8::StaticOrder S; S.init(stok, D, c.G, c.bid);
                pg8::Gemm g{BIGP(bf16_t, B_ONA), WSP(bf16_t, WS_WBR), stok, D, 768}; pg8::EpiGateCat E{BIGP(u32x4, B_GATES), BIGP(bf16_t, B_MERGED)};
                pg8::gemm_phase<pg8::EpiGateCat, pg8::StaticOrder>(L, g, S, E); } PH_END
            PH_BEGIN(6) {
                pg8::Gemm g{BIGP(bf16_t, B_MERGED), WSP(bf16_t, WS_WOUT), stok, D, D}; pg8::StaticOrder S; S.init(stok, D, c.G, c.bid);
                pg8::EpiRes E{WSP(bf16_t, WS_XB) + sbase * D, (bf16_t*)c.out + sbase * D};
                pg8::gemm_phase<pg8::EpiRes, pg8::StaticOrder>(L, g, S, E); } PH_END
#ifndef LN1PROBE
#define LN1PROBE 0
#endif
            PH_BEGIN(7) if (LN1PROBE) { c.dry = 1; phase_ln1(ka, L, c); __syncthreads(); c.dry = 0; } phase_ln1(ka, L, c); PH_END
        }
        PH_BEGIN(8) phase_select(ka, L, c, c.bid < 16 ? 16 + c.bid : -1); PH_END
        PH_BEGIN(9) phase_gather(ka, L, c); PH_END
        for (int half = 0; half < 2; ++half) {
            PH_BEGIN(10) {
                pg8::Gemm g{BIGP(bf16_t, half ? B_XY1 : B_XY0), (const bf16_t*)(WSP(unsigned char, WS_WGU) + (size_t)half * 8 * 4096 * D), 8 * CAP, 8 * 4096, D / 2}; pg8::MoeOrder S; S.init(8, CAP / 256, 16, c.G, c.bid);
                pg8::EpiSwiglu E{BIGP(unsigned char, B_HID)};
                pg8::gemm_phase<pg8::EpiSwiglu, pg8::MoeOrder>(L, g, S, E); } PH_END
            PH_BEGIN(11) {
                pg8::Gemm g{BIGP(bf16_t, B_HID), (const bf16_t*)(WSP(unsigned char, WS_WD) + (size_t)half * 8 * D * DE), 8 * CAP, 8 * D, DE / 2}; pg8::MoeOrder S; S.init(8, CAP / 256, 4, c.G, c.bid);
                pg8::EpiDown E{BIGP(bf16_t, half ? B_XY1 : B_XY0), WSP(float, WS_GATEV) + (size_t)half * 8 * CAP};
                pg8::gemm_phase<pg8::EpiDown, pg8::MoeOrder>(L, g, S, E); } PH_END
        }
        PH_BEGIN(12) phase_ln2(ka, L, c); PH_END
    }
#undef PH_BEGIN
#undef PH_END
}

constexpr int N_PHASES = 2 * (1 + NSLAB * 7 + 2 + 4 + 1);

extern "C" void kernel_launch(void* const* d_in, const int* in_sizes, int n_in, void* d_out, int out_size, void* d_ws, size_t ws_size, hipStream_t stream) {
    static int grid = 0;
    if (grid == 0) {
        if (n_in != 20 || ws_size < WS_END) { fprintf(stderr, "kernel_launch: unexpected n_in %d or ws_size %zu (< %zu)\n", n_in, ws_size, (size_t)WS_END); grid = -1; return; }
        int dev = 0, cus = 0, per_cu = 0;
        if (hipGetDevice(&dev) != hipSuccess || hipDeviceGetAttribute(&cus, hipDeviceAttributeMultiprocessorCount, dev) != hipSuccess) { grid = -1; return; }
        if (hipFuncSetAttribute((const void*)fwd_kernel, hipFuncAttributeMaxDynamicSharedMemorySize, LDS_BYTES) != hipSuccess) { fprintf(stderr, "kernel_launch: hipFuncSetAttribute failed\n"); grid = -1; return; }
        if (hipOccupancyMaxActiveBlocksPerMultiprocessor(&per_cu, (const void*)fwd_kernel, 512, LDS_BYTES) != hipSuccess || per_cu < 1) fprintf(stderr, "kernel_launch: occupancy query says %d\n", per_cu);
        (void)hipGetLastError();
        grid = cus;
    }
    if (grid < 0) return;
    (void)hipMemsetAsync((char*)d_ws + WS_CTL, 0, 1 * MiB, stream);
    Args a{};
    for (int i = 0; i < 20; ++i) a.in[i] = (const float*)d_in[i];
    a.out = (float*)d_out; a.ws = (unsigned char*)d_ws;
#if MK_N_LAUNCHES == 1
    a.ph_lo = 0; a.ph_hi = N_PHASES;
    hipLaunchKernelGGL(fwd_kernel, dim3(grid), dim3(512), LDS_BYTES, stream, a);
#else
    for (int p = 0; p < N_PHASES; ++p) { a.ph_lo = p; a.ph_hi = p + 1; hipLaunchKernelGGL(fwd_kernel, dim3(grid), dim3(512), LDS_BYTES, stream, a); }
#endif
}
```

Before: 8.921 ms.

## Quantize gates to u8, prefetch GDN prep inputs, streamline barriers and expert select

Branch merge gates are now stored as 8-bit unsigned values (sigmoid scaled by 255) instead of bf16, which halves gate write and read traffic in the gate and merge GEMM epilogues. The GDN prep loop prefetches the next unit's beta, alpha and conv weights into registers and LDS, and uses a cheaper LDS-only barrier in place of __syncthreads. Smaller changes software-pipeline the triangular solve, load the relative-position bias only for live tiles in neighbourhood attention, and rewrite expert-choice selection as a single pass with ballot and atomic compaction. Risks: gate precision drops to 8 bits, and selected indices may come out in a different order.

New measurement: 8.631 ms. -3.3%, faster.

```diff
diff --git a/kernel.hip b/kernel.hip
--- a/kernel.hip
+++ b/kernel.hip
@@ -28,8 +28,8 @@
 constexpr size_t B_PROJ = 0, B_GATES = 224 * MiB, B_BA = 416 * MiB, B_ONA = 420 * MiB, B_ODIL = 436 * MiB, B_OGDN = 452 * MiB, B_DILP = 476 * MiB, B_DILM = 500 * MiB, B_GSCR = 502 * MiB, B_MERGEF = 502 * MiB, B_MERGED = 630 * MiB;
 constexpr size_t B_XY0 = 0, B_XY1 = 160 * MiB, B_HID = 320 * MiB;
 constexpr int GSTRIDE = 41216;
-constexpr int LDS_BYTES = 147456;
-constexpr int LDS_MISC = 145408;
+constexpr int LDS_BYTES = 151552;
+constexpr int LDS_MISC = 145408, LDS_CW = LDS_MISC + 256;
 
 DI unsigned pk2(float lo, float hi) { f32x2 v = {lo, hi}; bf16x2v b = __builtin_convertvector(v, bf16x2v); return __builtin_bit_cast(unsigned, b); }
 DI unsigned pk4_fp8(float a, float b, float c, float d) {
@@ -40,6 +40,7 @@
 DI float frsq(float x) { return __builtin_amdgcn_rsqf(x); }
 DI float sigmoidf_(float x) { return frcp(1.0f + __expf(-x)); }
 DI float siluf_(float x) { return x * frcp(1.0f + __expf(-x)); }
+DI void lds_barrier() { asm volatile("s_waitcnt lgkmcnt(0)\n\ts_barrier" ::: "memory"); }
 DI float wave_sum(float v) {
 #pragma unroll
     for (int o = 1; o < 64; o <<= 1) v += __shfl_xor(v, o);
@@ -222,31 +223,33 @@
 };
 struct EpiGates {
     static constexpr bool PERM = true, SEG = false, FP8 = true;
-    u32x4* G;
+    unsigned char* G;
+    static __device__ __forceinline__ unsigned q4(const f32x4& v) { unsigned r = 0u;
+#pragma unroll
+        for (int j = 0; j < 4; ++j) r = __builtin_amdgcn_cvt_pk_u8_f32(fmaxf(sigmoidf_(v[j]) * 255.0f, 1.0f), j, r);
+        return r; }
     __device__ __forceinline__ void operator()(const f32x4 (&acc)[2][2][4][2], const Unit& u, int wr, int wc, int fr, int fq) const {
 #pragma unroll
         for (int ai = 0; ai < 2; ++ai)
 #pragma unroll
             for (int m = 0; m < 4; ++m) {
-                unsigned boff = (unsigned)(((u.pm * 12 + u.pn) * (16 * 512) + ((wr * 4 + wc) * 64 + fq * 16 + fr)) * 16 + ((ai * 4 + m) * 2) * 8192); asm volatile("" : "+v"(boff));
-#pragma unroll
-                for (int bj = 0; bj < 2; ++bj) { f32x4 v0 = acc[ai][bj][m][0] * 0.03125f, v1 = acc[ai][bj][m][1] * 0.03125f;
-#pragma unroll
-                    for (int j = 0; j < 4; ++j) { v0[j] = sigmoidf_(v0[j]); v1[j] = sigmoidf_(v1[j]); }
-                    u32x4 w; w.x = pk2(v0[0], v0[1]); w.y = pk2(v0[2], v0[3]); w.z = pk2(v1[0], v1[1]); w.w = pk2(v1[2], v1[3]);
-                    *(u32x4*)((unsigned char*)G + (boff + bj * 8192)) = w; }
+                unsigned boff = (unsigned)(((u.pm * 12 + u.pn) * (16 * 512) + ((wr * 4 + wc) * 64 + fq * 16 + fr)) * 8 + ((ai * 4 + m) * 2) * 4096); asm volatile("" : "+v"(boff));
+#pragma unroll
+                for (int bj = 0; bj < 2; ++bj) { u32x2 w; w.x = q4(acc[ai][bj][m][0] * 0.03125f); w.y = q4(acc[ai][bj][m][1] * 0.03125f);
+                    *(u32x2*)(G + (boff + bj * 4096)) = w; }
                 asm volatile("" ::: "memory"); }
     }
 };
 struct EpiGateCat {
     static constexpr bool PERM = true, SEG = true, FP8 = false;
-    const u32x4* GT; bf16_t* MB;
+    const u32x2* GT; bf16_t* MB;
+    static __device__ __forceinline__ float ub(unsigned x, int j) { return (float)((x >> (8 * j)) & 0xffu); }
     __device__ __forceinline__ void mid(f32x4 (&acc)[2][2][4][2], const Unit& u, int seg, int wr, int wc, int fr, int fq) const {
 #pragma unroll
         for (int ai = 0; ai < 2; ++ai) {
             int toff = (wr * 4 + wc) * 64 + fq * 16 + fr; asm volatile("" : "+v"(toff));
-            const u32x4* ga = GT + ((size_t)u.pm * 12 + seg * 4 + u.pn) * (16 * 512) + toff; const u32x4* gb = ga + (size_t)4 * 16 * 512;
-            u32x4 A_[4][2], B_[4][2];
+            const u32x2* ga = GT + ((size_t)u.pm * 12 + seg * 4 + u.pn) * (16 * 512) + toff; const u32x2* gb = ga + (size_t)4 * 16 * 512;
+            u32x2 A_[4][2], B_[4][2];
 #pragma unroll
             for (int m = 0; m < 4; ++m)
 #pragma unroll
@@ -254,9 +257,9 @@
 #pragma unroll
             for (int m = 0; m < 4; ++m)
 #pragma unroll
-                for (int bj = 0; bj < 2; ++bj) { const u32x4 a_ = A_[m][bj], b_ = B_[m][bj]; f32x4& v0 = acc[ai][bj][m][0]; f32x4& v1 = acc[ai][bj][m][1];
-                    v0[0] *= bflo(a_.x) * frcp(bflo(b_.x)); v0[1] *= bfhi(a_.x) * frcp(bfhi(b_.x)); v0[2] *= bflo(a_.y) * frcp(bflo(b_.y)); v0[3] *= bfhi(a_.y) * frcp(bfhi(b_.y));
-                    v1[0] *= bflo(a_.z) * frcp(bflo(b_.z)); v1[1] *= bfhi(a_.z) * frcp(bfhi(b_.z)); v1[2] *= bflo(a_.w) * frcp(bflo(b_.w)); v1[3] *= bfhi(a_.w) * frcp(bfhi(b_.w)); }
+                for (int bj = 0; bj < 2; ++bj) { const u32x2 a_ = A_[m][bj], b_ = B_[m][bj]; f32x4& v0 = acc[ai][bj][m][0]; f32x4& v1 = acc[ai][bj][m][1];
+#pragma unroll
+                    for (int j = 0; j < 4; ++j) { v0[j] *= ub(a_.x, j) * frcp(ub(b_.x, j)); v1[j] *= ub(a_.y, j) * frcp(ub(b_.y, j)); } }
             asm volatile("" ::: "memory"); }
     }
     __device__ __forceinline__ void operator()(const f32x4 (&acc)[2][2][4][2], const Unit& u, int wr, int wc, int fr, int fq) const {
@@ -265,8 +268,8 @@
         for (int ai = 0; ai < 2; ++ai) {
             int rowb = row0 + ai * HALF; asm volatile("" : "+v"(rowb)); bf16_t* mp0 = MB + (size_t)rowb * D + col0;
             int toff = (wr * 4 + wc) * 64 + fq * 16 + fr; asm volatile("" : "+v"(toff));
-            const u32x4* gc = GT + ((size_t)u.pm * 12 + 8 + u.pn) * (16 * 512) + toff;
-            u32x4 gw[4][2];
+            const u32x2* gc = GT + ((size_t)u.pm * 12 + 8 + u.pn) * (16 * 512) + toff;
+            u32x2 gw[4][2];
 #pragma unroll
             for (int m = 0; m < 4; ++m)
 #pragma unroll
@@ -274,8 +277,8 @@
 #pragma unroll
             for (int m = 0; m < 4; ++m)
 #pragma unroll
-                for (int bj = 0; bj < 2; ++bj) { const u32x4 g_ = gw[m][bj]; const f32x4 v0 = acc[ai][bj][m][0], v1 = acc[ai][bj][m][1]; u32x4 w;
-                    w.x = pk2(v0[0] * bflo(g_.x), v0[1] * bfhi(g_.x)); w.y = pk2(v0[2] * bflo(g_.y), v0[3] * bfhi(g_.y)); w.z = pk2(v1[0] * bflo(g_.z), v1[1] * bfhi(g_.z)); w.w = pk2(v1[2] * bflo(g_.w), v1[3] * bfhi(g_.w));
+                for (int bj = 0; bj < 2; ++bj) { const u32x2 g_ = gw[m][bj]; const f32x4 v0 = acc[ai][bj][m][0] * (1.0f / 255.0f), v1 = acc[ai][bj][m][1] * (1.0f / 255.0f); u32x4 w;
+                    w.x = pk2(v0[0] * ub(g_.x, 0), v0[1] * ub(g_.x, 1)); w.y = pk2(v0[2] * ub(g_.x, 2), v0[3] * ub(g_.x, 3)); w.z = pk2(v1[0] * ub(g_.y, 0), v1[1] * ub(g_.y, 1)); w.w = pk2(v1[2] * ub(g_.y, 2), v1[3] * ub(g_.y, 3));
                     *(u32x4*)(mp0 + (size_t)(m * 16) * D + bj * HALF) = w; }
             asm volatile("" ::: "memory"); }
     }
@@ -499,7 +502,23 @@
 
 constexpr int PI_P0 = 0, PI_P1 = 9216, PI_INTRA = 18432, PI_AM = 27648, PI_TT = 45056, PI_TD0 = 54272, PI_TD1 = 60416, PI_PM = 65024, PI_VEC = 71168, PI_BYTES = 72704;
 constexpr int PI_WT = PI_AM, PI_UT = PI_TD0;
-DI void gdn_prep_pair(KArgs args, LAS unsigned char* L0, const Ctx& c, int pu) {
+struct PrepIn { float bl[2], al[2], cw[2]; };
+DI void gdn_prep_loads(KArgs args, const Ctx& c, int pu, PrepIn& in) {
+    int tid = c.tid; asm volatile("" : "+v"(tid));
+    { const float* cwg = args->in[4] + (size_t)c.layer * 5 * 1152 + 64 * (pu % 6);
+#pragma unroll
+        for (int k = 0; k < 2; ++k) { int i = tid + 512 * k; i = i < 960 ? i : 959; const int tp = i / 192, r = i % 192; in.cw[k] = cwg[tp * 1152 + (r >> 6) * 384 + (r & 63)]; } }
+    const int dir = tid >> 8, tg = tid & 255, head = pu % 6, gch = pu / 6, cps = c.seqlen >> 6, seq = gch / cps, n = gch % cps, ia = tg >> 3, p = tg & 7, tr = ia + 32 * dir;
+    const float* BA = BIGP(float, B_BA);
+#pragma unroll
+    for (int h2 = 0; h2 < 2; ++h2) { const int i = ia + 32 * h2, tokl = dir ? 63 - i : i; const float* bar = BA + (size_t)(seq * c.seqlen + n * 64 + tokl) * 32;
+        in.bl[h2] = bar[dir * 6 + head]; in.al[h2] = bar[12 + dir * 6 + head]; }
+}
+DI void gdn_prep_put_cw(LAS unsigned char* L0, const Ctx& c, const PrepIn& in) {
+    int tid = c.tid; asm volatile("" : "+v"(tid)); LAS float* CW = (LAS float*)(L0 + LDS_CW);
+    CW[tid] = in.cw[0]; if (tid < 448) CW[tid + 512] = in.cw[1];
+}
+DI void gdn_prep_pair(KArgs args, LAS unsigned char* L0, const Ctx& c, int pu, PrepIn& in, int pu_next) {
     int tid = c.tid; asm volatile("" : "+v"(tid)); const int lane = tid & 63, wave = __builtin_amdgcn_readfirstlane(tid >> 6), l = c.layer;
     const int dir = wave >> 2, wg = wave & 3, tg = tid & 255, head = pu % 6, gch = pu / 6, inst = (gch * 6 + head) * 2 + dir;
     const int cps = c.seqlen >> 6, seq = gch / cps, n = gch % cps;
@@ -518,7 +537,7 @@
     {   float q1[8], k1[8], v1[8];
 #pragma unroll
         for (int j = 0; j < 8; ++j) { q1[j] = 0.f; k1[j] = 0.f; v1[j] = 0.f; }
-        const float* cw = args->in[4] + (size_t)l * 5 * 1152 + 64 * head + 8 * p;
+        const LAS float* cw = (const LAS float*)(L0 + LDS_CW) + 8 * p;
         const int tr = ia + 32 * dir;
         u32x4 rqa[5], rka[5], rva[5];
 #pragma unroll
@@ -526,8 +545,8 @@
             const bf16_t* rp = PROJ + (size_t)(seq * c.seqlen + ppc) * NPROJ + 64 * head + 8 * p;
             rqa[tp] = *(const u32x4*)(rp + C_QC); rka[tp] = *(const u32x4*)(rp + C_KC); rva[tp] = *(const u32x4*)(rp + C_VC); }
 #pragma unroll
-        for (int tp = 0; tp < 5; ++tp) { const float* w = cw + tp * 1152;
-            const f32x4 wq0 = *(const f32x4*)w, wq1 = *(const f32x4*)(w + 4), wk0 = *(const f32x4*)(w + 384), wk1 = *(const f32x4*)(w + 388), wv0 = *(const f32x4*)(w + 768), wv1 = *(const f32x4*)(w + 772);
+        for (int tp = 0; tp < 5; ++tp) { const LAS float* w = cw + tp * 192;
+            const f32x4 wq0 = *(const LAS f32x4*)w, wq1 = *(const LAS f32x4*)(w + 4), wk0 = *(const LAS f32x4*)(w + 64), wk1 = *(const LAS f32x4*)(w + 68), wv0 = *(const LAS f32x4*)(w + 128), wv1 = *(const LAS f32x4*)(w + 132);
             const int pp = n * 64 + tr + tp - 2; const bool inr = (pp >= 0 && pp < c.seqlen);
             { u32x4 rq = rqa[tp], rk = rka[tp], rv = rva[tp];
                 if (!inr) { rq = (u32x4){0u, 0u, 0u, 0u}; rk = rq; rv = rq; }
@@ -553,12 +572,12 @@
         *(LAS f32x4*)(XV + tr * 64 + 8 * p) = o0; *(LAS f32x4*)(XV + tr * 64 + 8 * p + 4) = o1; }
 #pragma unroll
     for (int h2 = 0; h2 < 2; ++h2) {
-        if (p == 0) { const int i = ia + 32 * h2, tokl = dir ? 63 - i : i; const float* bar = BA + (size_t)(seq * c.seqlen + n * 64 + tokl) * 32;
-            const float bl = bar[dir * 6 + head], al = bar[12 + dir * 6 + head];
+        if (p == 0) { const int i = ia + 32 * h2;
+            const float bl = in.bl[h2], al = in.al[h2];
             const float xx = al + args->in[6][l * 12 + dir * 6 + head];
             const float sp = xx > 20.f ? xx : log1pf(expf(xx));
             GV[i] = -expf(args->in[5][l * 12 + dir * 6 + head]) * sp; BV[i] = sigmoidf_(bl); } }
-    __syncthreads();
+    lds_barrier();
     float q[2][8], k[2][8], v[2][8];
 #pragma unroll
     for (int h2 = 0; h2 < 2; ++h2) { const int i = ia + 32 * h2, tokl = dir ? 63 - i : i;
@@ -578,7 +597,7 @@
 #pragma unroll
         for (int j = 0; j < 4; ++j) { wq[j] = pk2(q[h2][2 * j], q[h2][2 * j + 1]); wk[j] = pk2(k[h2][2 * j], k[h2][2 * j + 1]); }
         *(LAS u32x4*)(P0 + i * TLD + 8 * p) = wq; *(LAS u32x4*)(P1 + i * TLD + 8 * p) = wk; }
-    __syncthreads();
+    lds_barrier();
     { const int mat = wg >> 1, mt = wg & 1, hh = lane >> 5;
 #pragma unroll
         for (int nt = 0; nt < 2; ++nt) { const int jc = 32 * nt + (lane & 31);
@@ -588,18 +607,28 @@
             for (int r = 0; r < 16; ++r) { const int ii = 32 * mt + crow(r, hh); const float gi = GC[ii];
                 if (mat == 0) AM[ii * 68 + jc] = (jc < ii) ? BV[ii] * a[r] * __expf(gi - gj) : 0.f;
                 else INTRA[ii * TLD + jc] = (bf16_t)(pk2((jc <= ii) ? a[r] * __expf(gi - gj) : 0.f, 0.f) & 0xffffu); } } }
-    __syncthreads();
+    lds_barrier();
     if (wg == dir) {
-        const int b = lane >> 5, cidx = lane & 31; float t[32];
+        const int b = lane >> 5, cidx = lane & 31; float t[32]; typedef float f32x2_ __attribute__((ext_vector_type(2)));
 #pragma unroll
         for (int ii = 0; ii < 32; ++ii) t[ii] = (ii == cidx) ? 1.f : 0.f;
         const LAS float* Ab = AM + (32 * b) * 68 + 32 * b;
-#pragma unroll
-        for (int ii = 1; ii < 32; ++ii) { float acc = 0.f;
-#pragma unroll
-            for (int j4 = 0; j4 < ii; j4 += 4) { const f32x4 a4 = *(const LAS f32x4*)(Ab + ii * 68 + j4);
-                acc += a4[0] * t[j4]; acc += a4[1] * t[j4 + 1]; acc += a4[2] * t[j4 + 2]; acc += a4[3] * t[j4 + 3]; }
-            t[ii] -= acc; }
+        f32x4 rb[2][8];
+        rb[1][0] = *(const LAS f32x4*)(Ab + 68);
+        __builtin_amdgcn_sched_barrier(0);
+#pragma unroll
+        for (int ii = 1; ii < 32; ++ii) {
+            if (ii + 1 < 32) {
+#pragma unroll
+                for (int j4 = 0; j4 < ii + 1; j4 += 4) rb[(ii + 1) & 1][j4 >> 2] = *(const LAS f32x4*)(Ab + (ii + 1) * 68 + j4); }
+            __builtin_amdgcn_sched_barrier(0);
+            f32x2_ a0 = {0.f, 0.f}, a1 = {0.f, 0.f};
+#pragma unroll
+            for (int j4 = 0; j4 < ii; j4 += 4) { const f32x4 a4 = rb[ii & 1][j4 >> 2];
+                const f32x2_ tl = {t[j4], t[j4 + 1]}, th = {t[j4 + 2], t[j4 + 3]}, al = {a4[0], a4[1]}, ah = {a4[2], a4[3]};
+                a0 += al * tl; a1 += ah * th; }
+            a0 += a1; t[ii] -= a0.x + a0.y;
+            __builtin_amdgcn_sched_barrier(0); }
         LAS float* td = b ? TD1 : TD0; const int tds = b ? 36 : 48;
 #pragma unroll
         for (int ii = 0; ii < 32; ++ii) { td[ii * tds + cidx] = t[ii]; TT[(32 * b + ii) * TLD + 32 * b + cidx] = (bf16_t)(pk2(t[ii], 0.f) & 0xffffu); }
@@ -609,19 +638,19 @@
 #pragma unroll
         for (int j = 0; j < 8; ++j) { const int d = 8 * p + j, o_ = d * TLD + (i ^ tsw(d)); P0[o_] = (bf16_t)(pk2(k[h2][j] * be * eg, 0.f) & 0xffffu); P1[o_] = (bf16_t)(pk2(v[h2][j] * be, 0.f) & 0xffffu); } }
     { unsigned zz; asm volatile("v_mov_b32 %0, 0" : "=v"(zz)); u32x2 z; z.x = zz; z.y = zz; *(LAS u32x2*)(TT + (tg >> 3) * TLD + 32 + 4 * (tg & 7)) = z; }
-    __syncthreads();
+    lds_barrier();
     { const int qi = wg >> 1, qj = wg & 1, r16 = lane & 15, g4 = lane >> 4; f32x4 pc = {0.f, 0.f, 0.f, 0.f};
 #pragma unroll
         for (int kk = 0; kk < 8; ++kk) pc = __builtin_amdgcn_mfma_f32_16x16x4f32(AM[(32 + 16 * qi + r16) * 68 + 4 * kk + g4], TD0[(4 * kk + g4) * 48 + 16 * qj + r16], pc, 0, 0, 0);
 #pragma unroll
         for (int r = 0; r < 4; ++r) PM[(16 * qi + 4 * g4 + r) * 48 + 16 * qj + r16] = pc[r]; }
-    __syncthreads();
+    lds_barrier();
     { const int qi = wg >> 1, qj = wg & 1, r16 = lane & 15, g4 = lane >> 4; f32x4 pc = {0.f, 0.f, 0.f, 0.f};
 #pragma unroll
         for (int kk = 0; kk < 8; ++kk) pc = __builtin_amdgcn_mfma_f32_16x16x4f32(TD1[(16 * qi + r16) * 36 + 4 * kk + g4], PM[(4 * kk + g4) * 48 + 16 * qj + r16], pc, 0, 0, 0);
 #pragma unroll
         for (int r = 0; r < 4; ++r) TT[(32 + 16 * qi + 4 * g4 + r) * TLD + 16 * qj + r16] = (bf16_t)(pk2(-pc[r], 0.f) & 0xffffu); }
-    __syncthreads();
+    lds_barrier();
     { const int which = wg >> 1, mt = wg & 1, hh = lane >> 5;
 #pragma unroll
         for (int nt = 0; nt < 2; ++nt) { const int dc = 32 * nt + (lane & 31);
@@ -629,7 +658,7 @@
             LAS bf16_t* dst = (which ? UT : WT) + dc * TLD; const int sw = tsw(dc);
 #pragma unroll
             for (int g = 0; g < 4; ++g) { u32x2 w; w.x = pk2(a[4 * g], a[4 * g + 1]); w.y = pk2(a[4 * g + 2], a[4 * g + 3]); *(LAS u32x2*)(dst + ((32 * mt + 8 * g + 4 * hh) ^ sw)) = w; } } }
-    __syncthreads();
+    lds_barrier();
 #pragma unroll
     for (int h2 = 0; h2 < 2; ++h2) { const int i = ia + 32 * h2; const float gci = h2 ? gc1 : gc0, eg = __expf(gci), ekd = __expf(gcl - gci); u32x4 wqd;
 #pragma unroll
@@ -637,7 +666,8 @@
         *(LAS u32x4*)(P1 + i * TLD + 8 * p) = wqd;
 #pragma unroll
         for (int j = 0; j < 8; ++j) { const int d = 8 * p + j; P0[d * TLD + (i ^ tsw(d))] = (bf16_t)(pk2(k[h2][j] * ekd, 0.f) & 0xffffu); } }
-    __syncthreads();
+    lds_barrier();
+    if (pu_next >= 0) gdn_prep_loads(args, c, pu_next, in);
     { const int hh = lane >> 5, rr = lane & 31;
         if (wg == 0) {
 #pragma unroll
@@ -661,7 +691,8 @@
                 bf16x8* dp = (bf16x8*)(G + 24576) + (size_t)((nte * 2 + mti) * 2) * 64 + lane; dp[0] = pack8<0>(a); dp[64] = pack8<1>(a); }
             if (lane == 0) *(float*)(G + 40960) = __expf(gcl);
         } }
-    __syncthreads();
+    if (pu_next >= 0) gdn_prep_put_cw(L0, c, in);
+    lds_barrier();
 }
 
 DI void pv_accum(const f32x16 (&acc)[2][2], f32x16 (&o)[2][2], const LAS bf16_t* Vt, int lane) {
@@ -774,10 +805,14 @@
 #pragma unroll
         for (int nt = 0; nt < 2; ++nt) { const int qc = 32 * nt + rr; int ws = qc - 8; ws = ws < 0 ? 0 : (ws > 48 ? 48 : ws);
 #pragma unroll
-            for (int mt = 0; mt < 2; ++mt)
-#pragma unroll
-                for (int g = 0; g < 16; ++g) { const int kc = 32 * mt + crow(g, hh); const bool ok = (kc >= ws) && (kc < ws + 16);
-                    acc[mt][nt][g] = ok ? acc[mt][nt][g] * 0.125f + brow[ok ? (kc - qc + 15) : 0] : -1e30f; } }
+            for (int mt = 0; mt < 2; ++mt) {
+                const volatile LAS float* bp = brow + (32 * mt + 4 * hh - qc + 15); float bv[16];
+#pragma unroll
+                for (int g = 0; g < 16; ++g) { const bool live = (mt == nt) || (nt == 0 ? g < 4 : g >= 12);
+                    bv[g] = live ? bp[(g & 3) + 8 * (g >> 2)] : 0.f; }
+#pragma unroll
+                for (int g = 0; g < 16; ++g) { const bool live = (mt == nt) || (nt == 0 ? g < 4 : g >= 12); const int kc = 32 * mt + crow(g, hh); const bool ok = live && (kc >= ws) && (kc < ws + 16);
+                    acc[mt][nt][g] = ok ? acc[mt][nt][g] * 0.125f + bv[g] : -1e30f; } } }
         osm_update(acc, o, m, ls);
         pv_accum(acc, o, Vt, lane);
     }
@@ -845,7 +880,8 @@
 
 DI void phase_mix_a(KArgs args, LAS unsigned char* L, const Ctx& c) {
     const int N_PREP = (c.stok >> 6) * 6;
-    for (int u = c.bid; u < N_PREP; u += c.G) gdn_prep_pair(args, L, c, u);
+    PrepIn in; if (c.bid < N_PREP) { gdn_prep_loads(args, c, c.bid, in); gdn_prep_put_cw(L, c, in); lds_barrier(); }
+    for (int u = c.bid; u < N_PREP; u += c.G) gdn_prep_pair(args, L, c, u, in, u + c.G < N_PREP ? u + c.G : -1);
 }
 DI void attn_wave_units(KArgs args, LAS unsigned char* L, const Ctx& c) {
     int tid = c.tid; asm volatile("" : "+v"(tid)); const int lane = tid & 63, wave = __builtin_amdgcn_readfirstlane(tid >> 6);
@@ -947,7 +983,7 @@
                 const int i0 = 32 * mt + 8 * g + 4 * hh;
 #pragma unroll
                 for (int j = 0; j < 4; ++j) { const int ii = i0 + j, tl = dir ? 63 - ii : ii; OF[(dir * 64 + tl) * 68 + e] = (j == 0) ? v0 : (j == 1) ? v1 : (j == 2) ? v2 : v3; } } }
-        __syncthreads();
+        lds_barrier();
         { const int i = tid >> 3, p = tid & 7; const size_t tok = (size_t)gch * 64 + i;
             const LAS float* a = OF + i * 68 + 8 * p; const LAS float* b = OF + (64 + i) * 68 + 8 * p;
             float ov[8]; float ss = 0.f;
@@ -962,7 +998,7 @@
             for (int j = 0; j < 4; ++j) { r[2 * j] = ov[2 * j] * rs * nw[2 * j] * siluf_(bflo(zw[j])); r[2 * j + 1] = ov[2 * j + 1] * rs * nw[2 * j + 1] * siluf_(bfhi(zw[j])); }
             u32x4 w; w.x = pk2(r[0], r[1]); w.y = pk2(r[2], r[3]); w.z = pk2(r[4], r[5]); w.w = pk2(r[6], r[7]);
             *(u32x4*)(OG + tok * 768 + 64 * head + 8 * p) = w; }
-        __syncthreads();
+        lds_barrier();
     }
 }
 
@@ -1074,7 +1110,7 @@
     const int n = grp ? T_S : T_P, t0 = grp ? T_P : 0, C = n >> 3, slot0 = grp ? CAP_P : 0;
     const unsigned* v = (const unsigned*)(WSP(float, WS_AFF) + (size_t)e * T_ALL + t0);
     LAS unsigned* hist = (LAS unsigned*)L; LAS int* sh = (LAS int*)(L + 8192); LAS int* tmp = (LAS int*)(L + 8192 + 64);
-    unsigned prefix = 0u; int kk = C;
+    unsigned prefix = 0u; int kk = C, nbin = 0;
     for (int pass = 0; pass < 3; ++pass) {
         const int shift = pass == 0 ? 21 : (pass == 1 ? 10 : 0); const unsigned bmask = pass == 2 ? 1023u : 2047u;
         const unsigned mhi = pass == 0 ? 0u : (pass == 1 ? 0xFFE00000u : 0xFFFFFC00u);
@@ -1094,26 +1130,34 @@
             int cum = block_excl_scan((int)(hv[0] + hv[1] + hv[2] + hv[3]), tmp, tid, tot);
             const int c1 = cum + (int)hv.w, c2 = c1 + (int)hv.z, c3 = c2 + (int)hv.y, c4 = c3 + (int)hv.x;
             if (cum < kk && kk <= c4) { const int j = kk <= c1 ? 0 : (kk <= c2 ? 1 : (kk <= c3 ? 2 : 3)); const int cb = kk <= c1 ? cum : (kk <= c2 ? c1 : (kk <= c3 ? c2 : c3));
-                sh[0] = 2047 - 4 * tid - j; sh[1] = kk - cb; } }
+                sh[0] = 2047 - 4 * tid - j; sh[1] = kk - cb; sh[2] = (j == 0 ? c1 : (j == 1 ? c2 : (j == 2 ? c3 : c4))) - cb; } }
         __syncthreads();
-        prefix |= ((unsigned)sh[0]) << shift; kk = sh[1];
+        prefix |= ((unsigned)sh[0]) << shift; kk = sh[1]; nbin = sh[2];
         __syncthreads();
     }
     const unsigned thr = prefix;
-    const int per = n >> 9, i0 = tid * per;
-    int ngt = 0, ntie = 0;
-    for (int i = 0; i < per; i += 4) { const u32x4 x = *(const u32x4*)(v + i0 + i);
-#pragma unroll
-        for (int j = 0; j < 4; ++j) { ngt += (x[j] > thr); ntie += (x[j] == thr); } }
-    int tot;
-    const int tie_base = block_excl_scan(ntie, tmp, tid, tot);
-    int take = kk - tie_base; take = take < 0 ? 0 : (take > ntie ? ntie : take);
-    int pos = block_excl_scan(ngt + take, tmp, tid, tot);
     int* IDX = WSP(int, WS_IDX) + e * CAP + slot0;
-    int tr = 0;
-    for (int i = 0; i < per; i += 4) { const u32x4 x = *(const u32x4*)(v + i0 + i);
-#pragma unroll
-        for (int j = 0; j < 4; ++j) { bool s = x[j] > thr; if (x[j] == thr) { s = tr < take; ++tr; } if (s) { IDX[pos] = t0 + i0 + i + j; ++pos; } } }
+    LAS int* ctr = sh + 8;
+    if (tid == 0) ctr[0] = 0;
+    __syncthreads();
+    const bool ordered = kk < nbin; int tie_run = 0;
+    const int lane = tid & 63; const unsigned long long ltm = (1ull << lane) - 1ull;
+    for (int it = 0; it < (n >> 11); it += 4) {
+        u32x4 x4[4];
+#pragma unroll
+        for (int k = 0; k < 4; ++k) x4[k] = *(const u32x4*)(v + (it + k) * 2048 + 4 * tid);
+#pragma unroll
+        for (int k = 0; k < 4; ++k) { const u32x4 x = x4[k];
+            int tie_base = 0;
+            if (ordered) { const int tiec = (x[0] == thr) + (x[1] == thr) + (x[2] == thr) + (x[3] == thr); int tot; tie_base = tie_run + block_excl_scan(tiec, tmp, tid, tot); tie_run += tot; }
+            bool sj[4]; int off[4], tot4 = 0;
+#pragma unroll
+            for (int j = 0; j < 4; ++j) { bool s_ = x[j] > thr; if (x[j] == thr) { s_ = !ordered || tie_base < kk; ++tie_base; } sj[j] = s_;
+                const unsigned long long m = __ballot(s_); off[j] = tot4 + __popcll(m & ltm); tot4 += __popcll(m); }
+            int base = 0; if (lane == 0 && tot4 > 0) base = __hip_atomic_fetch_add(ctr, tot4, __ATOMIC_RELAXED, __HIP_MEMORY_SCOPE_WORKGROUP);
+            base = __builtin_amdgcn_readfirstlane(base);
+#pragma unroll
+            for (int j = 0; j < 4; ++j) if (sj[j]) IDX[base + off[j]] = t0 + (it + k) * 2048 + 4 * tid + j; } }
 }
 DI void phase_gather(KArgs args, LAS unsigned char* L, const Ctx& c) {
     const int lane = c.lane; const int* IDX = WSP(int, WS_IDX); const bf16_t* XB = WSP(bf16_t, WS_XB);
@@ -1172,14 +1216,14 @@
                     pg8::EpiInProj E{BIGP(bf16_t, B_PROJ), BIGP(float, B_BA)};
                     pg8::gemm_phase<pg8::EpiInProj, pg8::StaticOrder>(L, g, S, E); }
                   else { pg8::Gemm g{(const bf16_t*)(WSP(unsigned char, WS_XB8) + sbase * D), (const bf16_t*)WSP(unsigned char, WS_WG8), stok, 3072, D / 2}; pg8::StaticOrder S; S.init(stok, 3072, c.G, c.bid);
-                    pg8::EpiGates E{BIGP(u32x4, B_GATES)};
+                    pg8::EpiGates E{BIGP(unsigned char, B_GATES)};
                     pg8::gemm_phase<pg8::EpiGates, pg8::StaticOrder>(L, g, S, E); } } } PH_END
             PH_BEGIN(2) phase_mix_a(ka, L, c); PH_END
             PH_BEGIN(3) phase_scan(ka, L, c); PH_END
             PH_BEGIN(4) phase_gdn_out(ka, L, c); PH_END
             PH_BEGIN(5) {
                 pg8::StaticOrder S; S.init(stok, D, c.G, c.bid);
-                pg8::Gemm g{BIGP(bf16_t, B_ONA), WSP(bf16_t, WS_WBR), stok, D, 768}; pg8::EpiGateCat E{BIGP(u32x4, B_GATES), BIGP(bf16_t, B_MERGED)};
+                pg8::Gemm g{BIGP(bf16_t, B_ONA), WSP(bf16_t, WS_WBR), stok, D, 768}; pg8::EpiGateCat E{BIGP(u32x2, B_GATES), BIGP(bf16_t, B_MERGED)};
                 pg8::gemm_phase<pg8::EpiGateCat, pg8::StaticOrder>(L, g, S, E); } PH_END
             PH_BEGIN(6) {
                 pg8::Gemm g{BIGP(bf16_t, B_MERGED), WSP(bf16_t, WS_WOUT), stok, D, D}; pg8::StaticOrder S; S.init(stok, D, c.G, c.bid);
```
